# Optimization experiments

Measured on AMD Instinct MI355X. Metric: run time of the kernel, lower is better.

The kernel has to match this reference:

```python
"""One inference step of a 1-layer hybrid streaming encoder (parallel head groups:
chunked spatial-gating MLP + short gated convolution, then memory cross-attention,
then SwiGLU FFN; DeepNorm post-LayerNorm), run for two request groups sharing weights.

Inputs:
  x_prompt      (BATCH, SEQ, D_MODEL)            first SEQ frames of BATCH new streams
  x_sample      (DEC_BATCH, DEC_SEQ, D_MODEL)    next DEC_SEQ frames of DEC_BATCH running streams
  cache_mem_k   (DEPTH, DEC_BATCH, N_MEM, N_MEM_HEADS, MEM_HEAD_DIM)  memory keys (sample group)
  cache_mem_v   (DEPTH, DEC_BATCH, N_MEM, N_MEM_HEADS, MEM_HEAD_DIM)  memory values (sample group)
  state_conv    (DEPTH, DEC_BATCH, CONV_K-1, CONV_WIDTH)  last 2 gated conv-input rows
  mem_prompt    (BATCH, N_MEM, D_MODEL)          memory tokens of the prompt group
  weights (leading DEPTH axis).
Outputs (tuple):
  y_prompt         (BATCH, SEQ, D_MODEL)
  y_sample         (DEC_BATCH, DEC_SEQ, D_MODEL)
  mem_k_prompt     (DEPTH, BATCH, N_MEM, N_MEM_HEADS, MEM_HEAD_DIM)
  mem_v_prompt     (DEPTH, BATCH, N_MEM, N_MEM_HEADS, MEM_HEAD_DIM)
  conv_prompt      (DEPTH, BATCH, CONV_K-1, CONV_WIDTH)
  conv_sample      (DEPTH, DEC_BATCH, CONV_K-1, CONV_WIDTH)
  sgu_v_sample     (DEPTH, DEC_BATCH, DEC_SEQ, N_SGU_HEADS, SGU_HEAD_DIM)  normalised v rows
                   of the new (partial) 128-chunk opened at position PAST_LEN
"""
import jax, jax.numpy as jnp
from jax import lax
import numpy as np

D_MODEL = 1024
BATCH = 8
SEQ = 8192
DEPTH = 1
DEC_BATCH = 16
DEC_SEQ = 32

CHUNK = 64
SGU_CHUNK = 128
N_SGU_HEADS = 4
SGU_WIDTH = D_MODEL // 2
SGU_HEAD_DIM = SGU_WIDTH // N_SGU_HEADS
CONV_WIDTH = D_MODEL // 2
CONV_K = 3
MIX_WIDTH = SGU_WIDTH + CONV_WIDTH
IN_PROJ = 2 * SGU_WIDTH + 3 * CONV_WIDTH
N_MEM = 256
N_MEM_HEADS = 4
MEM_HEAD_DIM = D_MODEL // N_MEM_HEADS
D_FF = -(-8 * D_MODEL // (3 * 256)) * 256
ALPHA = (2.0 * DEPTH) ** 0.25
BETA = (8.0 * DEPTH) ** -0.25
LN_EPS = 1e-5


def _layernorm(x, g, b):
    xf = x.astype(jnp.float32)
    mu = jnp.mean(xf, axis=-1, keepdims=True)
    xc = xf - mu
    var = jnp.mean(jnp.square(xc), axis=-1, keepdims=True)
    return (xc * lax.rsqrt(var + LN_EPS) * g + b).astype(x.dtype)


def _chunk_mask(n):
    idx = jnp.arange(n) // CHUNK
    return idx[None, :] <= idx[:, None]


def _sgu_prompt(u, v, w_s, b_s):
    bsz, s = v.shape[0], v.shape[1]
    n = s // SGU_CHUNK
    w = jnp.where(_chunk_mask(SGU_CHUNK)[None], w_s, 0.0).astype(v.dtype)
    vc = v.reshape(bsz, n, SGU_CHUNK, N_SGU_HEADS, SGU_HEAD_DIM)
    mixed = jnp.einsum('hij,bnjhc->bnihc', w, vc) + b_s.T[None, None, :, :, None]
    return u * mixed.reshape(u.shape)


def _sgu_sample(u, v, w_s, b_s):
    t = v.shape[1]
    w = jnp.where(_chunk_mask(t)[None], w_s[:, :t, :t], 0.0).astype(v.dtype)
    mixed = jnp.einsum('hij,bjhc->bihc', w, v) + b_s[:, :t].T[None, :, :, None]
    return u * mixed


def _layer(x, conv_prev, mem_k, mem_v, sgu_fn,
           w_in, sgu_ln_g, sgu_ln_b, w_s, b_s, w_conv, w_out, ln_mix_g, ln_mix_b,
           w_q, w_mem_o, ln_mem_g, ln_mem_b,
           w_gate, w_up, w_down, ln_ffn_g, ln_ffn_b):
    bsz, s, _ = x.shape
    z = x @ w_in
    u, v, gb, gc, xin = jnp.split(
        z, np.cumsum([SGU_WIDTH, SGU_WIDTH, CONV_WIDTH, CONV_WIDTH]).tolist(), axis=-1)
    u = u.reshape(bsz, s, N_SGU_HEADS, SGU_HEAD_DIM)
    v = _layernorm(v.reshape(bsz, s, N_SGU_HEADS, SGU_HEAD_DIM), sgu_ln_g, sgu_ln_b)
    a_out = sgu_fn(u, v, w_s, b_s).reshape(bsz, s, SGU_WIDTH)
    cx = gc * xin
    cat = jnp.concatenate([conv_prev, cx], axis=1)
    conv = (cat[:, 0:s] * w_conv[0] + cat[:, 1:s + 1] * w_conv[1]
            + cat[:, 2:s + 2] * w_conv[2])
    conv_state = cat[:, -(CONV_K - 1):]
    b_out = gb * conv
    mix = jnp.concatenate([a_out, b_out], axis=-1) @ w_out
    x = _layernorm(ALPHA * x + mix, ln_mix_g, ln_mix_b)
    q = (x @ w_q).reshape(bsz, s, N_MEM_HEADS, MEM_HEAD_DIM)
    sc = jnp.einsum('bshd,bmhd->bhsm', q, mem_k).astype(jnp.float32) * (MEM_HEAD_DIM ** -0.5)
    p = jax.nn.softmax(sc, axis=-1).astype(x.dtype)
    o = jnp.einsum('bhsm,bmhd->bshd', p, mem_v).reshape(bsz, s, D_MODEL)
    x = _layernorm(ALPHA * x + o @ w_mem_o, ln_mem_g, ln_mem_b)
    f = (jax.nn.silu(x @ w_gate) * (x @ w_up)) @ w_down
    x = _layernorm(ALPHA * x + f, ln_ffn_g, ln_ffn_b)
    return x, conv_state, v


def setup_inputs(seed: int = 0) -> dict:
    key = jax.random.key(seed)
    ks = iter(jax.random.split(key, 40))
    nrm = lambda shape, scale: jax.random.normal(next(ks), shape, jnp.float32) * scale
    gain = lambda shape: 1.0 + nrm(shape, 0.01)
    L = DEPTH
    return {
        'x_prompt': nrm((BATCH, SEQ, D_MODEL), 1.0),
        'x_sample': nrm((DEC_BATCH, DEC_SEQ, D_MODEL), 1.0),
        'cache_mem_k': nrm((L, DEC_BATCH, N_MEM, N_MEM_HEADS, MEM_HEAD_DIM), 1.0),
        'cache_mem_v': nrm((L, DEC_BATCH, N_MEM, N_MEM_HEADS, MEM_HEAD_DIM), BETA),
        'state_conv': nrm((L, DEC_BATCH, CONV_K - 1, CONV_WIDTH), 1.0),
        'mem_prompt': nrm((BATCH, N_MEM, D_MODEL), 1.0),
        'w_in': nrm((L, D_MODEL, IN_PROJ), D_MODEL ** -0.5),
        'sgu_ln_g': gain((L, N_SGU_HEADS, SGU_HEAD_DIM)),
        'sgu_ln_b': nrm((L, N_SGU_HEADS, SGU_HEAD_DIM), 0.01),
        'w_s': nrm((L, N_SGU_HEADS, SGU_CHUNK, SGU_CHUNK), SGU_CHUNK ** -0.5),
        'b_s': gain((L, N_SGU_HEADS, SGU_CHUNK)),
        'w_conv': nrm((L, CONV_K, CONV_WIDTH), CONV_K ** -0.5),
        'w_out': nrm((L, MIX_WIDTH, D_MODEL), BETA * MIX_WIDTH ** -0.5),
        'ln_mix_g': gain((L, D_MODEL)),
        'ln_mix_b': nrm((L, D_MODEL), 0.01),
        'w_q': nrm((L, D_MODEL, D_MODEL), D_MODEL ** -0.5),
        'w_mem_k': nrm((L, D_MODEL, D_MODEL), D_MODEL ** -0.5),
        'w_mem_v': nrm((L, D_MODEL, D_MODEL), BETA * D_MODEL ** -0.5),
        'w_mem_o': nrm((L, D_MODEL, D_MODEL), BETA * D_MODEL ** -0.5),
        'ln_mem_g': gain((L, D_MODEL)),
        'ln_mem_b': nrm((L, D_MODEL), 0.01),
        'w_gate': nrm((L, D_MODEL, D_FF), D_MODEL ** -0.5),
        'w_up': nrm((L, D_MODEL, D_FF), D_MODEL ** -0.5),
        'w_down': nrm((L, D_FF, D_MODEL), BETA * D_FF ** -0.5),
        'ln_ffn_g': gain((L, D_MODEL)),
        'ln_ffn_b': nrm((L, D_MODEL), 0.01),
    }


def reference(x_prompt, x_sample, cache_mem_k, cache_mem_v, state_conv, mem_prompt,
              w_in, sgu_ln_g, sgu_ln_b, w_s, b_s, w_conv, w_out, ln_mix_g, ln_mix_b,
              w_q, w_mem_k, w_mem_v, w_mem_o, ln_mem_g, ln_mem_b,
              w_gate, w_up, w_down, ln_ffn_g, ln_ffn_b):
    hp, hs = x_prompt, x_sample
    bp = x_prompt.shape[0]
    mk_p, mv_p, cv_p, cv_s, sv_s = [], [], [], [], []
    for l in range(DEPTH):
        shared = (w_in[l], sgu_ln_g[l], sgu_ln_b[l], w_s[l], b_s[l], w_conv[l], w_out[l],
                  ln_mix_g[l], ln_mix_b[l], w_q[l], w_mem_o[l], ln_mem_g[l], ln_mem_b[l],
                  w_gate[l], w_up[l], w_down[l], ln_ffn_g[l], ln_ffn_b[l])
        mk = (mem_prompt @ w_mem_k[l]).reshape(bp, N_MEM, N_MEM_HEADS, MEM_HEAD_DIM)
        mv = (mem_prompt @ w_mem_v[l]).reshape(bp, N_MEM, N_MEM_HEADS, MEM_HEAD_DIM)
        pad = jnp.zeros((bp, CONV_K - 1, CONV_WIDTH), hp.dtype)
        hp, cp, _ = _layer(hp, pad, mk, mv, _sgu_prompt, *shared)
        hs, cs, vs = _layer(hs, state_conv[l], cache_mem_k[l], cache_mem_v[l], _sgu_sample, *shared)
        mk_p.append(mk); mv_p.append(mv); cv_p.append(cp); cv_s.append(cs); sv_s.append(vs)
    mem_k_prompt = jnp.stack(mk_p)
    mem_v_prompt = jnp.stack(mv_p)
    conv_prompt = jnp.stack(cv_p)
    conv_sample = jnp.stack(cv_s)
    sgu_v_sample = jnp.stack(sv_s)
    return (hp, hs, mem_k_prompt, mem_v_prompt, conv_prompt, conv_sample, sgu_v_sample)
```

## Files before the change

### kernel.hip

```cpp
#include <hip/hip_runtime.h>
#include <hip/hip_cooperative_groups.h>
#include <cstdio>
namespace cg = cooperative_groups;

#define LAS __attribute__((address_space(3)))
typedef unsigned short bf16_t;
typedef short bf16x8 __attribute__((ext_vector_type(8)));
typedef float f32x4 __attribute__((ext_vector_type(4)));
typedef unsigned u32x4 __attribute__((ext_vector_type(4)));
typedef unsigned u32x2 __attribute__((ext_vector_type(2)));

constexpr int TP = 65536, TS = 512, TT = TP + TS;
constexpr int DM = 1024, NZ = 2560, DFF = 2816;
constexpr float ALPHA = 1.189207115002721f;
constexpr float LN_EPS = 1e-5f;
constexpr float QSCALE = 0.0625f * 1.4426950408889634f;

constexpr size_t O_Y = 0, O_YS = 67108864, O_MK = 67633152, O_MV = 69730304, O_CP = 71827456, O_CS = 71835648, O_SV = 71852032;
constexpr size_t W_XB = 0, W_ZA = (size_t)TT * 1024 * 2, W_R2 = W_ZA + (size_t)TP * DFF * 2, W_RH = W_R2 + (size_t)TP * 1024 * 2, W_SM = W_RH + (size_t)TP * 1024 * 2;
constexpr size_t S_Z = W_SM, S_R2 = S_Z + (size_t)TS * NZ * 2, S_R3 = S_R2 + (size_t)TS * 1024 * 2, S_H = S_R3 + (size_t)TS * 1024 * 2, S_ACT = S_H + (size_t)TS * 1024 * 2, W_W = S_ACT + (size_t)TS * DFF * 2;
constexpr size_t W_WIN = W_W, W_WOUT = W_WIN + 5242880, W_WQ = W_WOUT + 2097152, W_WMO = W_WQ + 2097152, W_WMKV = W_WMO + 2097152,
                 W_WGU = W_WMKV + 4194304, W_WD = W_WGU + 11534336, W_MEMB = W_WD + 5767168, W_KB = W_MEMB + 4194304, W_VT = W_KB + 12582912,
                 W_WSB = W_VT + 12582912, W_ST = W_WSB + 131072  , W_CV = W_ST + 3 * (size_t)TT * 8  ,
                 W_WQS = W_CV + 2 * 1024 * 4 + 2 * 5632 * 4  , W_WGUS = W_WQS + 2097152, W_CNT = W_WGUS + 11534336  ,
                 W_END = W_CNT + (16 + 256 + 64) * 64;

struct Job { const float* src; bf16_t* dst; const float* rowscale; int lds_, ldd, tiles_c, tile_start, mode, pad; };
constexpr int NJOBS = 28;
struct Params {
    const float* in[26];
    float* out;
    unsigned char* ws;
    Job jobs[NJOBS];
    int total_tiles, pad;
};

__device__ __forceinline__ unsigned cvt_pk_bf16(float lo, float hi) { unsigned r; asm volatile("v_cvt_pk_bf16_f32 %0, %1, %2" : "=v"(r) : "v"(lo), "v"(hi)); return r; }
__device__ __forceinline__ float bf2f(unsigned short b) { return __uint_as_float(((unsigned)b) << 16); }
__device__ __forceinline__ float bflo(unsigned w) { return __uint_as_float(w << 16); }
__device__ __forceinline__ float bfhi(unsigned w) { return __uint_as_float(w & 0xffff0000u); }

constexpr int BM = 256, BK = 64, HALF = 128, HTB = HALF * BK * 2, STAGE_BYTES = 8 * HTB, NXCD = 8, WGM = 8;
__device__ __forceinline__ int lds_byte(int r, int c) { const int st = (r >> 4) * 2 + (c >> 5), rr = r & 15, cc = c & 31, ob = rr * 64 + cc * 2; return st * 1024 + (ob ^ (((ob >> 9) & 1) << 5)); }
__device__ __forceinline__ void stage_rc(int b, int& R, int& C) { const int st = b / 1024, sb = b % 1024, swz = sb ^ (((sb >> 9) & 1) << 5); R = (st >> 1) * 16 + swz / 64; C = (st & 1) * 32 + (swz % 64) / 2; }
__device__ __forceinline__ int perm32(int rho) { const int n = rho >> 4, i = rho & 15; return 8 * (i >> 2) + 4 * n + (i & 3); }

struct Unit { int pm, pn, kind; const char* a; const char* b; };

struct OrderMap {
    int nM, nN, nwg, G, c;
    __device__ __forceinline__ void init(int nM_, int nN_, int G_, int c_) { nM = nM_; nN = nN_; nwg = nM * nN; G = G_; c = c_; }
    __device__ __forceinline__ bool map(int L, int& pm, int& pn) const {
        if (L >= nwg) return false;
        int wgid = L; { const int q = nwg / NXCD, r = nwg % NXCD, xcd = wgid % NXCD, off = wgid / NXCD; wgid = (xcd < r ? xcd * (q + 1) : r * (q + 1) + (xcd - r) * q) + off; }
        const int nig = WGM * nN, gid = wgid / nig, fm = gid * WGM, gsz = (nM - fm) < WGM ? (nM - fm) : WGM;
        pm = fm + ((wgid % nig) % gsz); pn = (wgid % nig) / gsz; return true;
    }
};
struct OrderPlain {
    OrderMap o; const char* A; const char* B; size_t astep, bstep;
    __device__ __forceinline__ bool next(int i, Unit& u) const { if (!o.map(i * o.G + o.c, u.pm, u.pn)) return false; u.kind = 0; u.a = A + (size_t)u.pm * astep; u.b = B + (size_t)u.pn * bstep; return true; }
};
struct OrderZ {
    OrderMap o; const char* A; const char* B; const char* A2; const char* B2;
    __device__ __forceinline__ bool next(int i, Unit& u) const {
        const int L = i * o.G + o.c;
        if (o.map(L, u.pm, u.pn)) { u.kind = 0; u.a = A + (size_t)u.pm * (256 * 1024 * 2); u.b = B + (size_t)u.pn * (256 * 1024 * 2); return true; }
        const int L2 = L - o.nwg; if (L2 >= 64) return false;
        u.kind = 1; u.pm = L2 >> 3; u.pn = L2 & 7; u.a = A2 + (size_t)u.pm * (256 * 1024 * 2); u.b = B2 + (size_t)u.pn * (256 * 1024 * 2); return true;
    }
};
template <int MODE> struct OrderAttn {
    OrderMap o; const char* A; const char* B;
    __device__ __forceinline__ bool next(int i, Unit& u) const {
        if (!o.map(i * o.G + o.c, u.pm, u.pn)) return false; u.kind = 0;
        u.a = A + ((size_t)u.pm * 256 * 1024 + (size_t)u.pn * 256) * 2;
        u.b = MODE == 0 ? B + ((size_t)(u.pm >> 5) * 256 * 1024 + (size_t)u.pn * 256) * 2 : B + ((size_t)(u.pm >> 5) * 1024 + (size_t)u.pn * 256) * 256 * 2;
        return true;
    }
};

template <int N> struct OrderTeam {
    static constexpr int n = N; int nrt, w, pbase; const char* A; const char* B; size_t apanel, astep, bstep;
    __device__ __forceinline__ bool next(int i, Unit& u) const { if (i >= nrt) return false; const int L = i * 4 + w, pp = L / n, pn = L - pp * n; u.pm = pbase + pp; u.pn = pn; u.kind = 0;
        u.a = A + (size_t)u.pm * apanel + (size_t)pn * astep; u.b = B + (size_t)pn * bstep; return true; }
};
struct OrderKV {
    int G, c; const char* A2; const char* B2;
    __device__ __forceinline__ bool next(int i, Unit& u) const {
        const int L2 = i * G + c; if (L2 >= 64) return false;
        u.kind = 1; u.pm = L2 >> 3; u.pn = L2 & 7; u.a = A2 + (size_t)u.pm * (256 * 1024 * 2); u.b = B2 + (size_t)u.pn * (256 * 1024 * 2); return true;
    }
};

template <class Epi, class Sched>
__device__ __forceinline__ void gemm_phase(LAS unsigned char* lds, const int K, const int lda, const int ldb, const Sched& S, const Epi& E) {
    int tid = threadIdx.x; asm volatile("" : "+v"(tid));
    const int wid = __builtin_amdgcn_readfirstlane(tid >> 6), lane = tid & 63, wr = wid >> 2, wc = wid & 3, fr = lane & 15, fq = lane >> 4;
    const int nt = K / BK;
    unsigned voffA[2], voffB[2];
#pragma unroll
    for (int i = 0; i < 2; ++i) { int R, C; stage_rc(tid * 16 + i * 8192, R, C); const int Rb = (R & ~31) + perm32(R & 31);
        voffA[i] = (unsigned)(R * lda + C) * 2u; voffB[i] = (unsigned)(Rb * ldb + C) * 2u; }
    const size_t kstep = (size_t)(BK * 2);
    const size_t hstepA = (size_t)HALF * lda * 2, hstepB = (size_t)HALF * ldb * 2;
    const unsigned ldsw = (unsigned)wid * 1024u;
    const int aoff = lds_byte(wr * 64 + fr, fq * 8), boff = lds_byte(wc * 32 + fr, fq * 8);
#define PG8_SA(b, h) (((b) * 2 + (h)) * HTB)
#define PG8_SB(b, h) ((4 + (b) * 2 + (h)) * HTB)
#define PG8_STAGE(bufoff, gbase, voff) do { _Pragma("unroll") for (int _i = 0; _i < 2; ++_i) \
        __builtin_amdgcn_global_load_lds((const unsigned*)((const char*)(gbase) + (voff)[_i]), (LAS unsigned*)(lds + (bufoff) + ldsw + _i * 8192), 16, 0, 0); } while (0)
#define PG8_LDA(dst, b, h) do { _Pragma("unroll") for (int m = 0; m < 4; ++m) _Pragma("unroll") for (int k = 0; k < 2; ++k) dst[m][k] = *(const LAS bf16x8*)(lds + PG8_SA(b, h) + aoff + m * 2048 + k * 1024); } while (0)
#define PG8_LDB(dst, b, h) do { _Pragma("unroll") for (int n = 0; n < 2; ++n) _Pragma("unroll") for (int k = 0; k < 2; ++k) dst[n][k] = *(const LAS bf16x8*)(lds + PG8_SB(b, h) + boff + n * 2048 + k * 1024); } while (0)
#define PG8_MMA(ai, bj, At, Bt) do { __builtin_amdgcn_s_setprio(1); _Pragma("unroll") for (int m = 0; m < 4; ++m) _Pragma("unroll") for (int n = 0; n < 2; ++n) _Pragma("unroll") for (int k = 0; k < 2; ++k) \
        acc[ai][bj][m][n] = __builtin_amdgcn_mfma_f32_16x16x32_bf16(Bt[n][k], At[m][k], acc[ai][bj][m][n], 0, 0, 0); __builtin_amdgcn_s_setprio(0); } while (0)
#define PG8_WAIT_V(n) asm volatile("s_waitcnt vmcnt(" #n ")" ::: "memory")
#define PG8_WAIT_L(n) asm volatile("s_waitcnt lgkmcnt(" #n ")" ::: "memory")
#define PG8_BAR __builtin_amdgcn_s_barrier()
#define PG8_SCHED __builtin_amdgcn_sched_barrier(0)
    Unit cur, nxt; int ui = 0;
    if (!S.next(0, cur)) return;
    f32x4 acc[2][2][4][2];
#pragma unroll
    for (int a = 0; a < 2; ++a)
#pragma unroll
        for (int b = 0; b < 2; ++b)
#pragma unroll
            for (int m = 0; m < 4; ++m)
#pragma unroll
                for (int n = 0; n < 2; ++n) acc[a][b][m][n] = (f32x4){0.f, 0.f, 0.f, 0.f};
    bf16x8 At[4][2], B0[2][2], B1[2][2];
    const char* cA = cur.a; const char* cB = cur.b;
    E.prefetch(cur, lds, tid, 0);
    PG8_STAGE(PG8_SB(0, 0), cB, voffB); PG8_STAGE(PG8_SA(0, 0), cA, voffA); PG8_STAGE(PG8_SB(0, 1), cB + hstepB, voffB); PG8_STAGE(PG8_SA(0, 1), cA + hstepA, voffA);
    if (wr == 1) PG8_BAR;
    PG8_WAIT_V(4); PG8_BAR;
    PG8_STAGE(PG8_SB(1, 0), cB + kstep, voffB); PG8_STAGE(PG8_SA(1, 0), cA + kstep, voffA); PG8_STAGE(PG8_SB(1, 1), cB + hstepB + kstep, voffB);
    PG8_WAIT_V(6); PG8_BAR;
    for (;;) {
        const bool has_next = S.next(ui + 1, nxt);
        const char* nA = has_next ? nxt.a : cA; const char* nB = has_next ? nxt.b : cB;
        if (has_next) E.prefetch(nxt, lds, tid, (ui + 1) & 1);
        for (int t = 0; t < nt; t += 2) {
            const bool last = (t == nt - 2);
            const char* a1 = cA + (size_t)(t + 1) * kstep;
            const char* a2 = last ? nA : cA + (size_t)(t + 2) * kstep; const char* b2 = last ? nB : cB + (size_t)(t + 2) * kstep;
            const char* a3 = a2 + kstep; const char* b3 = b2 + kstep;
            PG8_LDB(B0, 0, 0); PG8_SCHED; PG8_LDA(At, 0, 0); PG8_STAGE(PG8_SA(1, 1), a1 + hstepA, voffA);
            PG8_WAIT_L(8); PG8_BAR; PG8_WAIT_L(0); PG8_MMA(0, 0, At, B0); PG8_BAR; PG8_SCHED;
            PG8_LDB(B1, 0, 1); PG8_STAGE(PG8_SB(0, 0), b2, voffB);
            PG8_BAR; PG8_WAIT_L(0); PG8_MMA(0, 1, At, B1); PG8_BAR;
            PG8_LDA(At, 0, 1); PG8_STAGE(PG8_SA(0, 0), a2, voffA);
            PG8_BAR; PG8_WAIT_L(0); PG8_MMA(1, 0, At, B0); PG8_BAR; PG8_SCHED;
            PG8_STAGE(PG8_SB(0, 1), b2 + hstepB, voffB);
            PG8_WAIT_V(6); PG8_BAR; PG8_MMA(1, 1, At, B1); PG8_BAR;
            PG8_LDB(B0, 1, 0); PG8_SCHED; PG8_LDA(At, 1, 0); PG8_STAGE(PG8_SA(0, 1), a2 + hstepA, voffA);
            PG8_WAIT_L(8); PG8_BAR; PG8_WAIT_L(0); PG8_MMA(0, 0, At, B0); PG8_BAR; PG8_SCHED;
            PG8_LDB(B1, 1, 1); PG8_STAGE(PG8_SB(1, 0), b3, voffB);
            PG8_BAR; PG8_WAIT_L(0); PG8_MMA(0, 1, At, B1); PG8_BAR;
            PG8_LDA(At, 1, 1); PG8_STAGE(PG8_SA(1, 0), a3, voffA);
            PG8_BAR; PG8_WAIT_L(0); PG8_MMA(1, 0, At, B0); PG8_BAR; PG8_SCHED;
            PG8_STAGE(PG8_SB(1, 1), b3 + hstepB, voffB);
            PG8_WAIT_V(6); PG8_BAR; PG8_MMA(1, 1, At, B1); PG8_BAR;
        }
        E(acc, cur, wr, wc, fr, fq, lds, ui & 1);
        if (!has_next) break;
#pragma unroll
        for (int a = 0; a < 2; ++a)
#pragma unroll
            for (int b = 0; b < 2; ++b)
#pragma unroll
                for (int m = 0; m < 4; ++m)
#pragma unroll
                    for (int n = 0; n < 2; ++n) acc[a][b][m][n] = (f32x4){0.f, 0.f, 0.f, 0.f};
        cur = nxt; cA = nA; cB = nB; ++ui;
    }
    PG8_WAIT_V(0);
    if (wr == 0) PG8_BAR;
    PG8_BAR;
#undef PG8_SA
#undef PG8_SB
#undef PG8_STAGE
#undef PG8_LDA
#undef PG8_LDB
#undef PG8_MMA
#undef PG8_WAIT_V
#undef PG8_WAIT_L
#undef PG8_SCHED
}

#define EPI_ARGS f32x4 (&acc)[2][2][4][2], const Unit& u, int wr, int wc, int fr, int fq, LAS unsigned char* lds, int pb
#define EPI_NOPF __device__ __forceinline__ void prefetch(const Unit&, LAS unsigned char*, int, int) const {}
constexpr int X_RMS = STAGE_BYTES, X_ROWS = STAGE_BYTES + 8192  , X_VEC = STAGE_BYTES + 16384  ;
#define EPI_LOOP_AM _Pragma("unroll") for (int ai = 0; ai < 2; ++ai) _Pragma("unroll") for (int m = 0; m < 4; ++m)

__device__ __forceinline__ u32x4 pack8(const f32x4 a, const f32x4 b, const float s) {
    u32x4 w; w.x = cvt_pk_bf16(a[0] * s, a[1] * s); w.y = cvt_pk_bf16(a[2] * s, a[3] * s); w.z = cvt_pk_bf16(b[0] * s, b[1] * s); w.w = cvt_pk_bf16(b[2] * s, b[3] * s); return w;
}
struct EpiBf16 {
    EPI_NOPF
    bf16_t* O; int ldc; float scale;
    __device__ __forceinline__ void operator()(EPI_ARGS) const {
        const int row0 = u.pm * BM + wr * 64 + fr, col0 = u.pn * BM + wc * 32 + 8 * fq;
        EPI_LOOP_AM { bf16_t* rowp = O + (size_t)(row0 + ai * HALF + m * 16) * ldc + col0;
#pragma unroll
            for (int bj = 0; bj < 2; ++bj) *(u32x4*)(rowp + bj * HALF) = pack8(acc[ai][bj][m][0], acc[ai][bj][m][1], scale); }
    }
};
struct EpiZ {
    EPI_NOPF
    bf16_t* Z; float* outk; float* outv; bf16_t* kb; bf16_t* vt;
    __device__ __forceinline__ void operator()(EPI_ARGS) const {
        const int row0 = u.pm * BM + wr * 64 + fr, col0 = u.pn * BM + wc * 32 + 8 * fq;
        if (u.kind == 0) {
            EPI_LOOP_AM { bf16_t* rowp = Z + (size_t)(row0 + ai * HALF + m * 16) * NZ + col0;
#pragma unroll
                for (int bj = 0; bj < 2; ++bj) *(u32x4*)(rowp + bj * HALF) = pack8(acc[ai][bj][m][0], acc[ai][bj][m][1], 1.0f); }
        } else if (u.pn < 4) {
            EPI_LOOP_AM { const size_t off = (size_t)(row0 + ai * HALF + m * 16) * 1024 + col0;
#pragma unroll
                for (int bj = 0; bj < 2; ++bj) { *(f32x4*)(outk + off + bj * HALF) = acc[ai][bj][m][0]; *(f32x4*)(outk + off + bj * HALF + 4) = acc[ai][bj][m][1];
                    *(u32x4*)(kb + off + bj * HALF) = pack8(acc[ai][bj][m][0], acc[ai][bj][m][1], 1.0f); } }
        } else {
            EPI_LOOP_AM { const int row = row0 + ai * HALF + m * 16, b = row >> 8, mm = row & 255; const size_t off = (size_t)row * 1024 + (col0 - 1024);
#pragma unroll
                for (int bj = 0; bj < 2; ++bj) { *(f32x4*)(outv + off + bj * HALF) = acc[ai][bj][m][0]; *(f32x4*)(outv + off + bj * HALF + 4) = acc[ai][bj][m][1];
                    const u32x4 w = pack8(acc[ai][bj][m][0], acc[ai][bj][m][1], 1.0f);
                    bf16_t* vp = vt + ((size_t)b * 1024 + (col0 - 1024) + bj * HALF) * 256 + mm;
                    vp[0 * 256] = (bf16_t)(w.x & 0xffff); vp[1 * 256] = (bf16_t)(w.x >> 16); vp[2 * 256] = (bf16_t)(w.y & 0xffff); vp[3 * 256] = (bf16_t)(w.y >> 16);
                    vp[4 * 256] = (bf16_t)(w.z & 0xffff); vp[5 * 256] = (bf16_t)(w.z >> 16); vp[6 * 256] = (bf16_t)(w.w & 0xffff); vp[7 * 256] = (bf16_t)(w.w >> 16); } }
        }
    }
};
__device__ __forceinline__ void row_mu_rstd(const float* st, int row, float& mu, float& rstd) {
    const float s = st[(size_t)row * 2], q = st[(size_t)row * 2 + 1]; mu = s * (1.0f / 1024.0f); rstd = rsqrtf(fmaxf(q * (1.0f / 1024.0f) - mu * mu, 0.f) + LN_EPS);
}
__device__ __forceinline__ void unpack8(const u32x4 w, f32x4& a, f32x4& b) { a = (f32x4){bflo(w.x), bfhi(w.x), bflo(w.y), bfhi(w.y)}; b = (f32x4){bflo(w.z), bfhi(w.z), bflo(w.w), bfhi(w.w)}; }
__device__ __forceinline__ void stat8(const f32x4 a, const f32x4 b, float& sm, float& sq) {
    sm = ((a[0] + a[1]) + (a[2] + a[3])) + ((b[0] + b[1]) + (b[2] + b[3]));
    sq = ((a[0] * a[0] + a[1] * a[1]) + (a[2] * a[2] + a[3] * a[3])) + ((b[0] * b[0] + b[1] * b[1]) + (b[2] * b[2] + b[3] * b[3]));
    sm += __shfl_xor(sm, 16); sm += __shfl_xor(sm, 32); sq += __shfl_xor(sq, 16); sq += __shfl_xor(sq, 32);
}
struct EpiRes1 {
    EPI_NOPF
    const float* base; bf16_t* H; float* st;
    __device__ __forceinline__ void operator()(EPI_ARGS) const {
        const int row0 = u.pm * BM + wr * 64 + fr, col0 = u.pn * BM + wc * 32 + 8 * fq;
#pragma unroll
        for (int bj = 0; bj < 2; ++bj)
#pragma unroll
            for (int ai = 0; ai < 2; ++ai) {
                f32x4 x0[4], x1[4];
#pragma unroll
                for (int m = 0; m < 4; ++m) { const size_t off = (size_t)(row0 + ai * HALF + m * 16) * 1024 + col0 + bj * HALF; x0[m] = *(const f32x4*)(base + off); x1[m] = *(const f32x4*)(base + off + 4); }
#pragma unroll
                for (int m = 0; m < 4; ++m) { const int row = row0 + ai * HALF + m * 16; const size_t off = (size_t)row * 1024 + col0 + bj * HALF;
                    const u32x4 w = pack8(x0[m] * ALPHA + acc[ai][bj][m][0], x1[m] * ALPHA + acc[ai][bj][m][1], 1.0f);
                    *(u32x4*)(H + off) = w;
                    f32x4 h0, h1; unpack8(w, h0, h1); float sm, sq; stat8(h0, h1, sm, sq);
                    if (fq == 0) { unsafeAtomicAdd(st + (size_t)row * 2, sm); unsafeAtomicAdd(st + (size_t)row * 2 + 1, sq); } }
                asm volatile("" ::: "memory"); }
    }
};
template <bool FINAL> struct EpiRes2 {
    EPI_NOPF
    bf16_t* H; float* Yout; const float* sp; const float* gp; const float* bp; float* sn;
    __device__ __forceinline__ void operator()(EPI_ARGS) const {
        const int row0 = u.pm * BM + wr * 64 + fr, col0 = u.pn * BM + wc * 32 + 8 * fq;
        typedef float f32x2 __attribute__((ext_vector_type(2)));
        float mu[2][4], rstd[2][4]; u32x4 hw[4];
#pragma unroll
        for (int m = 0; m < 4; ++m) hw[m] = *(const u32x4*)(H + (size_t)(row0 + m * 16) * 1024 + col0);
        EPI_LOOP_AM { const f32x2 t_ = *(const LAS f32x2*)(lds + X_ROWS + ((u.pm & 3) * 256 + ai * HALF + wr * 64 + m * 16 + fr) * 8); mu[ai][m] = t_.x; rstd[ai][m] = t_.y; }
#pragma unroll
        for (int bj = 0; bj < 2; ++bj) {
            const f32x4 gp0 = *(const f32x4*)(gp + col0 + bj * HALF), gp1 = *(const f32x4*)(gp + col0 + bj * HALF + 4), bp0 = *(const f32x4*)(bp + col0 + bj * HALF), bp1 = *(const f32x4*)(bp + col0 + bj * HALF + 4);
#pragma unroll
            for (int ai = 0; ai < 2; ++ai) {
                if (bj + ai > 0) {
#pragma unroll
                    for (int m = 0; m < 4; ++m) hw[m] = *(const u32x4*)(H + (size_t)(row0 + ai * HALF + m * 16) * 1024 + col0 + bj * HALF); }
#pragma unroll
                for (int m = 0; m < 4; ++m) { const int row = row0 + ai * HALF + m * 16; const size_t off = (size_t)row * 1024 + col0 + bj * HALF;
                    f32x4 a, b; unpack8(hw[m], a, b);
                    f32x4 h0 = ((a - mu[ai][m]) * rstd[ai][m] * gp0 + bp0) * ALPHA + acc[ai][bj][m][0], h1 = ((b - mu[ai][m]) * rstd[ai][m] * gp1 + bp1) * ALPHA + acc[ai][bj][m][1];
                    if (FINAL) { *(f32x4*)(Yout + off) = h0; *(f32x4*)(Yout + off + 4) = h1; }
                    else { const u32x4 w = pack8(h0, h1, 1.0f); *(u32x4*)(H + off) = w; unpack8(w, h0, h1); }
                    float sm, sq; stat8(h0, h1, sm, sq);
                    if (fq == 0) { unsafeAtomicAdd(sn + (size_t)row * 2, sm); unsafeAtomicAdd(sn + (size_t)row * 2 + 1, sq); } }
                asm volatile("" ::: "memory"); }
        }
    }
};
struct EpiFoldBf16 {
    bf16_t* O; const float* G; const float* Bc; float scale;
    __device__ __forceinline__ void prefetch(const Unit& u, LAS unsigned char* lds, int tid, int pb) const {
        const float* src = (tid < 256 ? G : Bc - 256) + u.pn * BM + tid;
        __builtin_amdgcn_global_load_lds((const unsigned*)src, (LAS unsigned*)(lds + X_VEC + pb * 2048 + (tid >> 6) * 256), 4, 0, 0);
    }
    __device__ __forceinline__ void operator()(EPI_ARGS) const {
        typedef float f32x2 __attribute__((ext_vector_type(2)));
        const int row0 = u.pm * BM + wr * 64 + fr, col0 = u.pn * BM + wc * 32 + 8 * fq;
        const LAS float* vec = (const LAS float*)(lds + X_VEC + pb * 2048) + wc * 32 + 8 * fq;
        f32x4 Gv[2][2], Bv[2][2];
#pragma unroll
        for (int bj = 0; bj < 2; ++bj)
#pragma unroll
            for (int n = 0; n < 2; ++n) { Gv[bj][n] = *(const LAS f32x4*)(vec + bj * HALF + 4 * n); Bv[bj][n] = *(const LAS f32x4*)(vec + 256 + bj * HALF + 4 * n); }
#pragma unroll
        for (int ai = 0; ai < 2; ++ai) {
#pragma unroll
            for (int m = 0; m < 4; ++m) { const int row = row0 + ai * HALF + m * 16;
                const f32x2 t_ = *(const LAS f32x2*)(lds + X_ROWS + ((u.pm & 3) * 256 + ai * HALF + wr * 64 + m * 16 + fr) * 8); const float m_ = t_.x, rs_ = t_.y;
#pragma unroll
                for (int bj = 0; bj < 2; ++bj) { const f32x4 a = (acc[ai][bj][m][0] - Gv[bj][0] * m_) * rs_ + Bv[bj][0], b = (acc[ai][bj][m][1] - Gv[bj][1] * m_) * rs_ + Bv[bj][1];
                    *(u32x4*)(O + (size_t)row * 1024 + col0 + bj * HALF) = pack8(a, b, scale); } }
            asm volatile("" ::: "memory"); }
    }
};
struct EpiSwiglu {
    bf16_t* act; const float* G; const float* Bc;
    __device__ __forceinline__ void prefetch(const Unit& u, LAS unsigned char* lds, int tid, int pb) const {
        const float* src = (tid < 256 ? G : Bc - 256) + u.pn * BM + tid;
        __builtin_amdgcn_global_load_lds((const unsigned*)src, (LAS unsigned*)(lds + X_VEC + pb * 2048 + (tid >> 6) * 256), 4, 0, 0);
    }
    __device__ __forceinline__ void operator()(EPI_ARGS) const {
        typedef float f32x2 __attribute__((ext_vector_type(2)));
        const int row0 = u.pm * BM + wr * 64 + fr, col0 = u.pn * HALF + wc * 32 + 8 * fq;
        const LAS float* vec = (const LAS float*)(lds + X_VEC + pb * 2048) + wc * 32 + 8 * fq;
        f32x4 Gg[2], Bg[2], Gu[2], Bu[2];
#pragma unroll
        for (int n = 0; n < 2; ++n) { Gg[n] = *(const LAS f32x4*)(vec + 4 * n); Bg[n] = *(const LAS f32x4*)(vec + 256 + 4 * n); Gu[n] = *(const LAS f32x4*)(vec + HALF + 4 * n); Bu[n] = *(const LAS f32x4*)(vec + 256 + HALF + 4 * n); }
#pragma unroll
        for (int ai = 0; ai < 2; ++ai) {
#pragma unroll
            for (int m = 0; m < 4; ++m) { const int row = row0 + ai * HALF + m * 16; f32x4 r[2];
                const f32x2 t_ = *(const LAS f32x2*)(lds + X_ROWS + ((u.pm & 3) * 256 + ai * HALF + wr * 64 + m * 16 + fr) * 8); const float m_ = t_.x, rs_ = t_.y;
#pragma unroll
                for (int n = 0; n < 2; ++n) { const f32x4 gv = (acc[ai][0][m][n] - Gg[n] * m_) * rs_ + Bg[n], uv = (acc[ai][1][m][n] - Gu[n] * m_) * rs_ + Bu[n];
#pragma unroll
                    for (int j = 0; j < 4; ++j) r[n][j] = gv[j] * uv[j] * __builtin_amdgcn_rcpf(1.0f + __builtin_amdgcn_exp2f(-1.4426950408889634f * gv[j])); }
                *(u32x4*)(act + (size_t)row * DFF + col0) = pack8(r[0], r[1], 1.0f); }
            asm volatile("" ::: "memory"); }
    }
};
struct EpiSoftmax {
    EPI_NOPF
    bf16_t* P;
    __device__ __forceinline__ void operator()(EPI_ARGS) const {
        typedef float f32x2 __attribute__((ext_vector_type(2)));
        LAS f32x2* RMS = (LAS f32x2*)(lds + STAGE_BYTES);
        EPI_LOOP_AM { float v = -3.0e38f;
#pragma unroll
            for (int bj = 0; bj < 2; ++bj)
#pragma unroll
                for (int n = 0; n < 2; ++n) { const f32x4 x = acc[ai][bj][m][n]; v = fmaxf(v, fmaxf(fmaxf(x[0], x[1]), fmaxf(x[2], x[3]))); }
            v = fmaxf(v, __shfl_xor(v, 16)); v = fmaxf(v, __shfl_xor(v, 32));
            float s = 0.f;
#pragma unroll
            for (int bj = 0; bj < 2; ++bj)
#pragma unroll
                for (int n = 0; n < 2; ++n) { f32x4 x = acc[ai][bj][m][n];
#pragma unroll
                    for (int j = 0; j < 4; ++j) x[j] = __builtin_amdgcn_exp2f(x[j] - v);
                    acc[ai][bj][m][n] = x; s += (x[0] + x[1]) + (x[2] + x[3]); }
            s += __shfl_xor(s, 16); s += __shfl_xor(s, 32);
            if (fq == 0) RMS[(ai * HALF + wr * 64 + m * 16 + fr) * 4 + wc] = (f32x2){v, s};
            asm volatile("" ::: "memory"); }
        asm volatile("s_waitcnt lgkmcnt(0)" ::: "memory"); __builtin_amdgcn_s_barrier(); asm volatile("" ::: "memory");
        const int row0 = u.pm * BM + wr * 64 + fr, col0 = u.pn * BM + wc * 32 + 8 * fq;
        EPI_LOOP_AM { const LAS f32x4* rp = (const LAS f32x4*)(RMS + (ai * HALF + wr * 64 + m * 16 + fr) * 4);
            const f32x4 p0 = rp[0], p1 = rp[1];
            const float M = fmaxf(fmaxf(p0[0], p0[2]), fmaxf(p1[0], p1[2]));
            const float tot = (p0[1] * __builtin_amdgcn_exp2f(p0[0] - M) + p0[3] * __builtin_amdgcn_exp2f(p0[2] - M)) + (p1[1] * __builtin_amdgcn_exp2f(p1[0] - M) + p1[3] * __builtin_amdgcn_exp2f(p1[2] - M));
            const float mo = wc == 0 ? p0[0] : (wc == 1 ? p0[2] : (wc == 2 ? p1[0] : p1[2]));
            const float inv = __builtin_amdgcn_exp2f(mo - M) / tot;
            bf16_t* rowp = P + (size_t)(row0 + ai * HALF + m * 16) * 1024 + col0;
#pragma unroll
            for (int bj = 0; bj < 2; ++bj) *(u32x4*)(rowp + bj * HALF) = pack8(acc[ai][bj][m][0], acc[ai][bj][m][1], inv);
            asm volatile("" ::: "memory"); }
    }
};

template <bool DUAL, class AP, class BP, class F>
__device__ __forceinline__ void small_gemm(LAS unsigned char* lds, const int nrt, const int ncg, const int K, const int lda, const int ldb, const AP aptr, const BP bptr, const F f) {
    int tid = threadIdx.x; asm volatile("" : "+v"(tid));
    const int lane = tid & 63, wid = __builtin_amdgcn_readfirstlane(tid >> 6), fr = lane & 15, fq = lane >> 4;
    const int grp = wid >> 2, sub = wid & 3;
    const int ntask = nrt * ncg, ksl = K >> 2;
    constexpr int NACC = DUAL ? 8 : 4;
    LAS f32x4* red = (LAS f32x4*)lds + grp * (3 * NACC * 64);
    for (int t0 = blockIdx.x * 2; t0 < ntask; t0 += gridDim.x * 2) {
        const bool act = t0 + grp < ntask; const int task = act ? t0 + grp : ntask - 1;
        const int rt = task % nrt, cg = task / nrt;
        f32x4 acc[4], acc2[4];
#pragma unroll
        for (int ct = 0; ct < 4; ++ct) { acc[ct] = (f32x4){0.f, 0.f, 0.f, 0.f}; acc2[ct] = (f32x4){0.f, 0.f, 0.f, 0.f}; }
        const bf16_t* ap = aptr(rt, cg) + (size_t)fr * lda + fq * 8 + sub * ksl;
        const bf16_t* bp[4];
#pragma unroll
        for (int ct = 0; ct < 4; ++ct) bp[ct] = bptr(rt, cg, ct) + (size_t)fr * ldb + fq * 8 + sub * ksl;
#pragma unroll 2
        for (int k0 = 0; k0 < ksl; k0 += 32) {
            const bf16x8 a = *(const bf16x8*)(ap + k0);
#pragma unroll
            for (int ct = 0; ct < 4; ++ct) { const bf16x8 b = *(const bf16x8*)(bp[ct] + k0); acc[ct] = __builtin_amdgcn_mfma_f32_16x16x32_bf16(b, a, acc[ct], 0, 0, 0);
                if (DUAL) { const bf16x8 b2 = *(const bf16x8*)(bp[ct] + (size_t)128 * ldb + k0); acc2[ct] = __builtin_amdgcn_mfma_f32_16x16x32_bf16(b2, a, acc2[ct], 0, 0, 0); } }
        }
        if (sub != 0) {
#pragma unroll
            for (int ct = 0; ct < 4; ++ct) { red[((sub - 1) * NACC + ct) * 64 + lane] = acc[ct]; if (DUAL) red[((sub - 1) * NACC + 4 + ct) * 64 + lane] = acc2[ct]; }
        }
        __syncthreads();
        if (act && sub == 0) {
#pragma unroll
            for (int w = 0; w < 3; ++w)
#pragma unroll
                for (int ct = 0; ct < 4; ++ct) { acc[ct] += red[(w * NACC + ct) * 64 + lane]; if (DUAL) acc2[ct] += red[(w * NACC + 4 + ct) * 64 + lane]; }
#pragma unroll
            for (int ct = 0; ct < 4; ++ct) f(rt * 16 + fr, cg * 64 + ct * 16 + fq * 4, acc[ct], acc2[ct]);
        }
        __syncthreads();
    }
}
__device__ __forceinline__ void colvec(const bf16_t* WS, const bf16_t* WT, int nrows, const float* b, float* G, float* Bc) {
    int tid = threadIdx.x; asm volatile("" : "+v"(tid));
    const int lane = tid & 63, wid = tid >> 6;
    for (int r = blockIdx.x * 8 + wid; r < nrows; r += gridDim.x * 8) {
        float sg = 0.f, sb = 0.f;
#pragma unroll
        for (int h = 0; h < 2; ++h) { const int k = h * 512 + lane * 8; const u32x4 w = *(const u32x4*)(WT + (size_t)r * 1024 + k), ws_ = *(const u32x4*)(WS + (size_t)r * 1024 + k);
            const f32x4 ba = *(const f32x4*)(b + k), bb = *(const f32x4*)(b + k + 4);
            sg += ((bflo(ws_.x) + bfhi(ws_.x)) + (bflo(ws_.y) + bfhi(ws_.y))) + ((bflo(ws_.z) + bfhi(ws_.z)) + (bflo(ws_.w) + bfhi(ws_.w)));
            sb += (bflo(w.x) * ba[0] + bfhi(w.x) * ba[1]) + (bflo(w.y) * ba[2] + bfhi(w.y) * ba[3]) + (bflo(w.z) * bb[0] + bfhi(w.z) * bb[1]) + (bflo(w.w) * bb[2] + bfhi(w.w) * bb[3]); }
#pragma unroll
        for (int o = 32; o >= 1; o >>= 1) { sg += __shfl_xor(sg, o); sb += __shfl_xor(sb, o); }
        if (lane == 0) { G[r] = sg; Bc[r] = sb; }
    }
}

__device__ __forceinline__ void cvt_rows(const float* src, bf16_t* dst, size_t n8, size_t t0, size_t nth) {
    size_t i = t0;
    for (; i + 3 * nth < n8; i += 4 * nth) {
        f32x4 a[4], b[4];
#pragma unroll
        for (int q = 0; q < 4; ++q) { a[q] = *(const f32x4*)(src + (i + q * nth) * 8); b[q] = *(const f32x4*)(src + (i + q * nth) * 8 + 4); }
#pragma unroll
        for (int q = 0; q < 4; ++q) *(u32x4*)(dst + (i + q * nth) * 8) = pack8(a[q], b[q], 1.0f);
    }
    for (; i < n8; i += nth) { const f32x4 a = *(const f32x4*)(src + i * 8), b = *(const f32x4*)(src + i * 8 + 4); *(u32x4*)(dst + i * 8) = pack8(a, b, 1.0f); }
}
__device__ __forceinline__ void phase_prep(const Params& p, LAS unsigned char* lds) {
    int tid = threadIdx.x; asm volatile("" : "+v"(tid));
    const size_t t0 = (size_t)blockIdx.x * 512 + tid, nth = (size_t)gridDim.x * 512;
    unsigned char* ws = p.ws;
    { unsigned* cn = (unsigned*)(ws + W_CNT); for (size_t i = t0; i < (16 + 256 + 64) * 16; i += nth) cn[i] = 0u; }
    { f32x4* st = (f32x4*)(ws + W_ST); for (size_t i = t0; i < (size_t)3 * TT * 2 / 4; i += nth) st[i] = (f32x4){0.f, 0.f, 0.f, 0.f}; }
    LAS bf16_t* tile = (LAS bf16_t*)lds;
    const int t = tid, r = t >> 3, cs = (t & 7) * 8;
    for (int tl0 = blockIdx.x * 4; tl0 < p.total_tiles; tl0 += gridDim.x * 4) {
        int j = 0;
#pragma unroll 1
        for (int k = 1; k < NJOBS; ++k) if (tl0 >= p.jobs[k].tile_start) j = k;
        const int lt0 = tl0 - p.jobs[j].tile_start, tc_n = p.jobs[j].tiles_c, mode = p.jobs[j].mode, ldsrc = p.jobs[j].lds_, ldd = p.jobs[j].ldd;
        const float* src = p.jobs[j].src; bf16_t* dst = p.jobs[j].dst; const float* rs = p.jobs[j].rowscale;
        f32x4 a[4], b[4];
#pragma unroll
        for (int q = 0; q < 4; ++q) { const int lt = lt0 + q, tr = lt / tc_n, tc = lt % tc_n;
            const float* sp = src + (size_t)(tr * 64 + r) * ldsrc + tc * 64 + cs;
            a[q] = *(const f32x4*)sp; b[q] = *(const f32x4*)(sp + 4);
            if (rs) { const float sc_ = rs[tr * 64 + r]; a[q] *= sc_; b[q] *= sc_; } }
#pragma unroll
        for (int q = 0; q < 4; ++q) *(LAS u32x4*)(tile + q * 4608 + r * 72 + cs) = pack8(a[q], b[q], 1.0f);
        __syncthreads();
#pragma unroll
        for (int q = 0; q < 4; ++q) { const int lt = lt0 + q, tr = lt / tc_n, tc = lt % tc_n;
            unsigned short e[8];
#pragma unroll
            for (int k = 0; k < 8; ++k) e[k] = tile[q * 4608 + (cs + k) * 72 + r];
            u32x4 w; w.x = e[0] | ((unsigned)e[1] << 16); w.y = e[2] | ((unsigned)e[3] << 16); w.z = e[4] | ((unsigned)e[5] << 16); w.w = e[6] | ((unsigned)e[7] << 16);
            const int sc = tc * 64 + r;
            const int drow = mode == 0 ? sc : ((sc >> 7) * 256 + (sc & 127) + (mode == 2 ? 128 : 0));
            *(u32x4*)(dst + (size_t)drow * ldd + tr * 64 + cs) = w; }
        __syncthreads();
    }
    bf16_t* xb = (bf16_t*)(ws + W_XB);
    cvt_rows(p.in[0], xb, (size_t)TP * 1024 / 8, t0, nth);
    cvt_rows(p.in[1], xb + (size_t)TP * 1024, (size_t)TS * 1024 / 8, t0, nth);
    cvt_rows(p.in[5], (bf16_t*)(ws + W_MEMB), (size_t)2048 * 1024 / 8, t0, nth);
    cvt_rows(p.in[2], (bf16_t*)(ws + W_KB) + (size_t)8 * 256 * 1024, (size_t)16 * 256 * 1024 / 8, t0, nth);
    { bf16_t* wsb = (bf16_t*)(ws + W_WSB); const float* w_s = p.in[9];
      for (size_t i = t0; i < 65536; i += nth) { const int ii = (int)((i >> 7) & 127), jj = (int)(i & 127); const float v = ((jj >> 6) <= (ii >> 6)) ? w_s[i] : 0.f; wsb[i] = (bf16_t)(cvt_pk_bf16(v, 0.f) & 0xffff); } }
}

struct SguW { const bf16_t* WSB; const float* lng; const float* lnb; const float* b_s; const float* w_conv; };
__device__ __forceinline__ void sgu_tile(LAS unsigned char* lds, const int t, const SguW& W, const bf16_t* Zt, const bf16_t* zm2, const float* st2, bf16_t* MCt, const int h, const int nvalid, float* sv_out, float* cs_out) {
    LAS bf16_t* vT = (LAS bf16_t*)lds;
    const int lane = t & 63, wid = t >> 6, fr = lane & 15, fq = lane >> 4;
    const int j = t >> 2, cseg = (t & 3) * 32;
    u32x4 vw[4];
    if (j < nvalid) {
#pragma unroll
        for (int q = 0; q < 4; ++q) vw[q] = *(const u32x4*)(Zt + (size_t)j * NZ + 512 + h * 128 + cseg + q * 8);
    }
    const int csg = t & 15, rg = t >> 4, j0 = h * 128 + csg * 8, rl0 = rg * 4;
    u32x4 gcw[6], xiw[6], gbw[4]; f32x4 sa[2][2];
    const bool cact = rl0 < nvalid;
    if (cact) {
#pragma unroll
        for (int rr = 0; rr < 6; ++rr) { const int rl = rl0 - 2 + rr;
            const bf16_t* zp = rl >= 0 ? Zt + (size_t)rl * NZ + j0 : (zm2 ? zm2 + (size_t)(rl + 2) * NZ + j0 : nullptr);
            if (zp) { gcw[rr] = *(const u32x4*)(zp + 1536); xiw[rr] = *(const u32x4*)(zp + 2048); }
            else { gcw[rr] = (u32x4){0u, 0u, 0u, 0u}; xiw[rr] = (u32x4){0u, 0u, 0u, 0u}; } }
#pragma unroll
        for (int rr = 0; rr < 4; ++rr) gbw[rr] = *(const u32x4*)(Zt + (size_t)(rl0 + rr) * NZ + 1024 + j0);
        if (st2 && rl0 == 0) {
#pragma unroll
            for (int rr = 0; rr < 2; ++rr) { sa[rr][0] = *(const f32x4*)(st2 + rr * 512 + j0); sa[rr][1] = *(const f32x4*)(st2 + rr * 512 + j0 + 4); } }
    }
    const bool mact = wid * 16 < nvalid;
    const int mi = wid * 16 + fr;
    u32x2 uw[8];
    if (mact) {
#pragma unroll
        for (int ct = 0; ct < 8; ++ct) uw[ct] = *(const u32x2*)(Zt + (size_t)mi * NZ + h * 128 + fq * 4 + ct * 16);
    }
    if (j < nvalid) {
        float v[32];
#pragma unroll
        for (int q = 0; q < 4; ++q) { const u32x4 w = vw[q];
            v[q * 8 + 0] = bflo(w.x); v[q * 8 + 1] = bfhi(w.x); v[q * 8 + 2] = bflo(w.y); v[q * 8 + 3] = bfhi(w.y); v[q * 8 + 4] = bflo(w.z); v[q * 8 + 5] = bfhi(w.z); v[q * 8 + 6] = bflo(w.w); v[q * 8 + 7] = bfhi(w.w); }
        float s = 0.f;
#pragma unroll
        for (int k = 0; k < 32; ++k) s += v[k];
        s += __shfl_xor(s, 1); s += __shfl_xor(s, 2);
        const float mu = s * (1.0f / 128.0f); float q2 = 0.f;
#pragma unroll
        for (int k = 0; k < 32; ++k) { const float d = v[k] - mu; q2 += d * d; }
        q2 += __shfl_xor(q2, 1); q2 += __shfl_xor(q2, 2);
        const float rstd = rsqrtf(q2 * (1.0f / 128.0f) + LN_EPS);
#pragma unroll
        for (int k = 0; k < 32; ++k) v[k] = (v[k] - mu) * rstd * W.lng[h * 128 + cseg + k] + W.lnb[h * 128 + cseg + k];
        if (sv_out) { float* sv = sv_out + ((size_t)j * 4 + h) * 128 + cseg;
#pragma unroll
            for (int q = 0; q < 8; ++q) *(f32x4*)(sv + q * 4) = (f32x4){v[q * 4], v[q * 4 + 1], v[q * 4 + 2], v[q * 4 + 3]}; }
#pragma unroll
        for (int k = 0; k < 32; k += 2) { const unsigned w = cvt_pk_bf16(v[k], v[k + 1]); vT[(cseg + k) * 136 + j] = (bf16_t)(w & 0xffff); vT[(cseg + k + 1) * 136 + j] = (bf16_t)(w >> 16); }
    } else {
#pragma unroll
        for (int k = 0; k < 32; ++k) vT[(cseg + k) * 136 + j] = 0;
    }
    if (cact) {
        float w0[8], w1[8], w2[8];
#pragma unroll
        for (int q = 0; q < 2; ++q) { const f32x4 a = *(const f32x4*)(W.w_conv + j0 + q * 4), b = *(const f32x4*)(W.w_conv + 512 + j0 + q * 4), c = *(const f32x4*)(W.w_conv + 1024 + j0 + q * 4);
#pragma unroll
            for (int k = 0; k < 4; ++k) { w0[q * 4 + k] = a[k]; w1[q * 4 + k] = b[k]; w2[q * 4 + k] = c[k]; } }
        float cx[6][8];
#pragma unroll
        for (int rr = 0; rr < 6; ++rr) { const u32x4 gc = gcw[rr], xi = xiw[rr];
            cx[rr][0] = bflo(gc.x) * bflo(xi.x); cx[rr][1] = bfhi(gc.x) * bfhi(xi.x); cx[rr][2] = bflo(gc.y) * bflo(xi.y); cx[rr][3] = bfhi(gc.y) * bfhi(xi.y);
            cx[rr][4] = bflo(gc.z) * bflo(xi.z); cx[rr][5] = bfhi(gc.z) * bfhi(xi.z); cx[rr][6] = bflo(gc.w) * bflo(xi.w); cx[rr][7] = bfhi(gc.w) * bfhi(xi.w); }
        if (st2 && rl0 == 0) {
#pragma unroll
            for (int rr = 0; rr < 2; ++rr)
#pragma unroll
                for (int k = 0; k < 4; ++k) { cx[rr][k] = sa[rr][0][k]; cx[rr][4 + k] = sa[rr][1][k]; } }
#pragma unroll
        for (int rr = 0; rr < 4; ++rr) { const u32x4 gb = gbw[rr];
            const float g[8] = {bflo(gb.x), bfhi(gb.x), bflo(gb.y), bfhi(gb.y), bflo(gb.z), bfhi(gb.z), bflo(gb.w), bfhi(gb.w)}; float o[8];
#pragma unroll
            for (int k = 0; k < 8; ++k) o[k] = g[k] * (cx[rr][k] * w0[k] + cx[rr + 1][k] * w1[k] + cx[rr + 2][k] * w2[k]);
            u32x4 w; w.x = cvt_pk_bf16(o[0], o[1]); w.y = cvt_pk_bf16(o[2], o[3]); w.z = cvt_pk_bf16(o[4], o[5]); w.w = cvt_pk_bf16(o[6], o[7]);
            *(u32x4*)(MCt + (size_t)(rl0 + rr) * 1024 + 512 + j0) = w; }
        if (cs_out && rl0 + 4 == nvalid) {
#pragma unroll
            for (int q = 0; q < 2; ++q) { *(f32x4*)(cs_out + j0 + q * 4) = (f32x4){cx[4][q * 4], cx[4][q * 4 + 1], cx[4][q * 4 + 2], cx[4][q * 4 + 3]};
                *(f32x4*)(cs_out + 512 + j0 + q * 4) = (f32x4){cx[5][q * 4], cx[5][q * 4 + 1], cx[5][q * 4 + 2], cx[5][q * 4 + 3]}; }
        }
    }
    __syncthreads();
    if (mact) {
        f32x4 acc[8];
#pragma unroll
        for (int ct = 0; ct < 8; ++ct) acc[ct] = (f32x4){0.f, 0.f, 0.f, 0.f};
        const int nks = (wid < 4) ? 2 : 4;
        const bf16_t* wp = W.WSB + ((size_t)h * 128 + mi) * 128 + fq * 8;
        for (int ks = 0; ks < nks; ++ks) {
            const bf16x8 a = *(const bf16x8*)(wp + ks * 32);
#pragma unroll
            for (int ct = 0; ct < 8; ++ct) { const bf16x8 b = *(const LAS bf16x8*)(vT + (ct * 16 + fr) * 136 + ks * 32 + fq * 8); acc[ct] = __builtin_amdgcn_mfma_f32_16x16x32_bf16(b, a, acc[ct], 0, 0, 0); }
        }
        const float bs = W.b_s[h * 128 + mi];
        bf16_t* op = MCt + (size_t)mi * 1024 + h * 128 + fq * 4;
#pragma unroll
        for (int ct = 0; ct < 8; ++ct) { u32x2 o; o.x = cvt_pk_bf16(bflo(uw[ct].x) * (acc[ct][0] + bs), bfhi(uw[ct].x) * (acc[ct][1] + bs)); o.y = cvt_pk_bf16(bflo(uw[ct].y) * (acc[ct][2] + bs), bfhi(uw[ct].y) * (acc[ct][3] + bs));
            *(u32x2*)(op + ct * 16) = o; }
    }
    __syncthreads();
}

__device__ __forceinline__ void ln_apply_rows(float* X, const float* st, const float* g, const float* b, const int row0, const int nrows, const int t) {
    const int cgi = t & 255, rsel = t >> 8;
    const f32x4 gv = *(const f32x4*)(g + cgi * 4), bv = *(const f32x4*)(b + cgi * 4);
    for (int r = rsel; r < nrows; r += 8) {
        f32x4 v[4]; float mu[4], rs[4];
#pragma unroll
        for (int q = 0; q < 4; ++q) { const int row = row0 + r + 2 * q; if (r + 2 * q < nrows) { v[q] = *(const f32x4*)(X + (size_t)row * 1024 + cgi * 4); row_mu_rstd(st, row, mu[q], rs[q]); } }
#pragma unroll
        for (int q = 0; q < 4; ++q) { const int row = row0 + r + 2 * q; if (r + 2 * q < nrows) *(f32x4*)(X + (size_t)row * 1024 + cgi * 4) = (v[q] - mu[q]) * rs[q] * gv + bv; }
    }
}

__device__ __forceinline__ void sample_scores(const bf16_t* Q, const bf16_t* KB, bf16_t* P, LAS unsigned char* lds) {
    typedef float f32x2 __attribute__((ext_vector_type(2)));
    int tid = threadIdx.x; asm volatile("" : "+v"(tid));
    const int lane = tid & 63, wid = tid >> 6, fr = lane & 15, fq = lane >> 4;
    if (blockIdx.x >= 128) return;
    LAS f32x2* RMS = (LAS f32x2*)lds;
    const int task = blockIdx.x, b = task >> 3, h = (task >> 1) & 3, rt = task & 1;
    const int row = b * 32 + rt * 16 + fr;
    const bf16_t* qp = Q + (size_t)row * 1024 + h * 256 + fq * 8;
    const bf16_t* kp = KB + ((size_t)(8 + b) * 256 + wid * 32 + fr) * 1024 + h * 256 + fq * 8;
    f32x4 acc[2] = {(f32x4){0.f, 0.f, 0.f, 0.f}, (f32x4){0.f, 0.f, 0.f, 0.f}};
#pragma unroll
    for (int k = 0; k < 8; ++k) { const bf16x8 qf = *(const bf16x8*)(qp + k * 32);
#pragma unroll
        for (int mt = 0; mt < 2; ++mt) { const bf16x8 kf = *(const bf16x8*)(kp + (size_t)mt * 16 * 1024 + k * 32); acc[mt] = __builtin_amdgcn_mfma_f32_16x16x32_bf16(kf, qf, acc[mt], 0, 0, 0); } }
    float mx = fmaxf(fmaxf(fmaxf(acc[0][0], acc[0][1]), fmaxf(acc[0][2], acc[0][3])), fmaxf(fmaxf(acc[1][0], acc[1][1]), fmaxf(acc[1][2], acc[1][3])));
    mx = fmaxf(mx, __shfl_xor(mx, 16)); mx = fmaxf(mx, __shfl_xor(mx, 32));
    float sm = 0.f;
#pragma unroll
    for (int mt = 0; mt < 2; ++mt)
#pragma unroll
        for (int j = 0; j < 4; ++j) { acc[mt][j] = __builtin_amdgcn_exp2f(acc[mt][j] - mx); sm += acc[mt][j]; }
    sm += __shfl_xor(sm, 16); sm += __shfl_xor(sm, 32);
    if (fq == 0) RMS[fr * 8 + wid] = (f32x2){mx, sm};
    __syncthreads();
    float M = -3.0e38f, tot = 0.f;
#pragma unroll
    for (int w = 0; w < 8; ++w) M = fmaxf(M, RMS[fr * 8 + w].x);
#pragma unroll
    for (int w = 0; w < 8; ++w) { const f32x2 v = RMS[fr * 8 + w]; tot += v.y * __builtin_amdgcn_exp2f(v.x - M); }
    const float inv = __builtin_amdgcn_exp2f(mx - M) / tot;
    bf16_t* pp = P + (size_t)row * 1024 + h * 256 + wid * 32 + fq * 4;
#pragma unroll
    for (int mt = 0; mt < 2; ++mt) { u32x2 w; w.x = cvt_pk_bf16(acc[mt][0] * inv, acc[mt][1] * inv); w.y = cvt_pk_bf16(acc[mt][2] * inv, acc[mt][3] * inv); *(u32x2*)(pp + mt * 16) = w; }
    __syncthreads();
}

#ifndef SM_WOUT
#define SM_WOUT 1
#endif
#ifndef SM_WQ
#define SM_WQ 1
#endif
#ifndef SM_WMO
#define SM_WMO 1
#endif
#ifndef SM_GU
#define SM_GU 1
#endif
#ifndef SM_DOWN
#define SM_DOWN 1
#endif
#ifndef SM_S
#define SM_S 1
#endif
#ifndef SM_PV
#define SM_PV 1
#endif
#ifndef SM_Z
#define SM_Z 1
#endif
__device__ __forceinline__ void signal_cnt(unsigned* cnt) {
    __syncthreads();
    if (threadIdx.x == 0) { __builtin_amdgcn_fence(__ATOMIC_RELEASE, "agent"); __hip_atomic_fetch_add(cnt, 1u, __ATOMIC_RELAXED, __HIP_MEMORY_SCOPE_AGENT); }
}
__device__ __forceinline__ void wait_cnt(unsigned* cnt, unsigned n) {
    if (threadIdx.x == 0) { while (__hip_atomic_load(cnt, __ATOMIC_RELAXED, __HIP_MEMORY_SCOPE_AGENT) < n) __builtin_amdgcn_s_sleep(8); }
    __syncthreads();
    __builtin_amdgcn_fence(__ATOMIC_ACQUIRE, "agent");
}
#define SG_A(base, ld) [=](int rt, int) { return (base) + (size_t)(rt * 16) * (ld); }
#define SG_B(base, ld) [=](int, int cg_, int ct) { return (base) + (size_t)(cg_ * 64 + ct * 16) * (ld); }
#define STAT_ADD(ST, row, h) do { unsafeAtomicAdd((ST) + (size_t)(row) * 2, (h[0] + h[1]) + (h[2] + h[3])); unsafeAtomicAdd((ST) + (size_t)(row) * 2 + 1, (h[0] * h[0] + h[1] * h[1]) + (h[2] * h[2] + h[3] * h[3])); } while (0)
__device__ __forceinline__ void fill_rowstats(LAS unsigned char* lds, const float* st, const int row0, const int t) {
    typedef float f32x2 __attribute__((ext_vector_type(2)));
#pragma unroll
    for (int q = 0; q < 2; ++q) { float mu, rstd; row_mu_rstd(st, row0 + t + q * 512, mu, rstd); *(LAS f32x2*)(lds + X_ROWS + (t + q * 512) * 8) = (f32x2){mu, rstd}; }
    __syncthreads();
}
__device__ __forceinline__ unsigned char* opaque_uniform(unsigned char* q) {
    unsigned lo = (unsigned)(unsigned long long)q, hi = (unsigned)((unsigned long long)q >> 32); asm volatile("" : "+v"(lo), "+v"(hi));
    lo = __builtin_amdgcn_readfirstlane(lo); hi = __builtin_amdgcn_readfirstlane(hi); return (unsigned char*)(((unsigned long long)hi << 32) | lo);
}
#define FRESH unsigned char* ws = opaque_uniform(p.ws)
#define Y (p.out)
#define XB ((bf16_t*)(ws + W_XB))
#define KB ((bf16_t*)(ws + W_KB))
#define VT ((bf16_t*)(ws + W_VT))
#define ST1 ((float*)(ws + W_ST))
#define ST2 ((float*)(ws + W_ST) + (size_t)TT * 2)
#define ST3 ((float*)(ws + W_ST) + (size_t)TT * 4)
#define GQ ((float*)(ws + W_CV))
#define BQ ((float*)(ws + W_CV) + 1024)
#define GGU ((float*)(ws + W_CV) + 2048)
#define BGU ((float*)(ws + W_CV) + 2048 + 5632)
#define g_mix (p.in[13])
#define b_mix (p.in[14])
#define g_mem (p.in[19])
#define b_mem (p.in[20])
#define CNT ((unsigned*)(ws + W_CNT))
#define ZF ((unsigned*)(ws + W_CNT) + 16 * 16)
#define sZ ((bf16_t*)(ws + S_Z))
#define sR2 ((bf16_t*)(ws + S_R2))
#define sR3 ((bf16_t*)(ws + S_R3))
#define sH ((bf16_t*)(ws + S_H))
#define sACT ((bf16_t*)(ws + S_ACT))
#define SW_INIT SguW SW; SW.WSB = (const bf16_t*)(ws + W_WSB); SW.lng = p.in[7]; SW.lnb = p.in[8]; SW.b_s = p.in[10]; SW.w_conv = p.in[11]
#define ZA ((bf16_t*)(ws + W_ZA))
#define TB ((unsigned*)(ws + W_CNT) + (16 + 256) * 16)
#define R2 ((bf16_t*)(ws + W_R2))
#define RH ((bf16_t*)(ws + W_RH))
__global__ void __launch_bounds__(512, 2) fwd_megakernel(Params p) {
    extern __shared__ __attribute__((aligned(16))) unsigned char shm[];
    LAS unsigned char* lds = (LAS unsigned char*)shm;
    cg::grid_group grid = cg::this_grid();
    const int G = (int)gridDim.x, c = (int)blockIdx.x;

    phase_prep(p, lds);
    grid.sync();
    { FRESH; OrderKV S; S.G = G; S.c = c; S.A2 = (const char*)(ws + W_MEMB); S.B2 = (const char*)(ws + W_WMKV);
      EpiZ E; E.Z = nullptr; E.outk = p.out + O_MK; E.outv = p.out + O_MV; E.kb = KB; E.vt = VT;
      gemm_phase(lds, 1024, 1024, 1024, S, E);
      const bf16_t* A = XB + (size_t)TP * 1024; const bf16_t* Bt = (const bf16_t*)(ws + W_WIN);
      small_gemm<false>(lds, 32, 40, 1024, 1024, 1024, SG_A(A, 1024), SG_B(Bt, 1024),
          [=](int r, int col, const f32x4 v, const f32x4) { u32x2 w; w.x = cvt_pk_bf16(v[0], v[1]); w.y = cvt_pk_bf16(v[2], v[3]); *(u32x2*)(sZ + (size_t)r * NZ + col) = w; });
      colvec((const bf16_t*)(ws + W_WQS), (const bf16_t*)(ws + W_WQ), 1024, b_mix, GQ, BQ);
      colvec((const bf16_t*)(ws + W_WGUS), (const bf16_t*)(ws + W_WGU), 5632, b_mem, GGU, BGU); }
    grid.sync();

    const int tx = c & 7, tw = (c >> 3) & 3, T = tx * 8 + (c >> 5), pb4 = 4 * T, bb = T >> 3;
    const int pm = pb4 + tw;
    int tid = threadIdx.x; asm volatile("" : "+v"(tid));
    int tbk = 0;
#define TEAM_BAR() do { FRESH; ++tbk; __syncthreads(); if (threadIdx.x == 0) { __builtin_amdgcn_fence(__ATOMIC_RELEASE, "agent"); unsigned* tb_ = TB + 16 * T; __hip_atomic_fetch_add(tb_, 1u, __ATOMIC_RELAXED, __HIP_MEMORY_SCOPE_AGENT); \
        while (__hip_atomic_load(tb_, __ATOMIC_RELAXED, __HIP_MEMORY_SCOPE_AGENT) < 4u * (unsigned)tbk) __builtin_amdgcn_s_sleep(2); } __syncthreads(); __builtin_amdgcn_fence(__ATOMIC_ACQUIRE, "agent"); } while (0)
    { FRESH; OrderTeam<10> S; { int n_ = 10; asm volatile("" : "+v"(n_)); S.nrt = __builtin_amdgcn_readfirstlane(n_); } S.w = tw; S.pbase = pb4; S.A = (const char*)XB; S.B = (const char*)(ws + W_WIN); S.apanel = 256 * 1024 * 2; S.astep = 0; S.bstep = 256 * 1024 * 2;
      EpiZ E; E.Z = ZA; E.outk = nullptr; E.outv = nullptr; E.kb = nullptr; E.vt = nullptr;
      if (SM_Z) gemm_phase(lds, 1024, 1024, 1024, S, E); }
    TEAM_BAR();
    if (threadIdx.x == 0) { FRESH; __hip_atomic_store(ZF + 16 * pm, 1u, __ATOMIC_RELAXED, __HIP_MEMORY_SCOPE_AGENT); }
    if (c < 64) { FRESH; SW_INIT; const int sb = c >> 2, sh = c & 3;
        sgu_tile(lds, tid, SW, sZ + (size_t)sb * 32 * NZ, nullptr, p.in[4] + (size_t)sb * 1024, sR2 + (size_t)sb * 32 * 1024, sh, 32, p.out + O_SV + (size_t)sb * 32 * 512, p.out + O_CS + (size_t)sb * 1024);
        signal_cnt(CNT + 16 * 0); }
    { FRESH; SW_INIT; const bool halo = (pm & 31) != 0;
      if (halo && tw == 0) wait_cnt(ZF + 16 * (pm - 1), 1u);
      const bf16_t* Zp = ZA + (size_t)pm * 256 * NZ; bf16_t* Mp = R2 + (size_t)pm * 256 * 1024;
      for (int tl = 0; tl < 8; ++tl) { const int blk = tl >> 2, h = tl & 3;
          const bf16_t* Zt = Zp + (size_t)blk * 128 * NZ;
          sgu_tile(lds, tid, SW, Zt, (blk || halo) ? Zt - 2 * NZ : nullptr, nullptr, Mp + (size_t)blk * 128 * 1024, h, 128, nullptr, (blk == 1 && (pm & 31) == 31) ? p.out + O_CP + (size_t)bb * 1024 : nullptr); } }
    TEAM_BAR();
    { FRESH; wait_cnt(CNT + 16 * 0, 64u);
      const bf16_t* Bt = (const bf16_t*)(ws + W_WOUT); const float* xs = p.in[1];
      small_gemm<false>(lds, 32, 16, 1024, 1024, 1024, SG_A(sR2, 1024), SG_B(Bt, 1024),
          [=](int r, int col, const f32x4 v, const f32x4) { const size_t off = (size_t)r * 1024 + col; const f32x4 hh = *(const f32x4*)(xs + off) * ALPHA + v;
              u32x2 w; w.x = cvt_pk_bf16(hh[0], hh[1]); w.y = cvt_pk_bf16(hh[2], hh[3]); *(u32x2*)(sH + off) = w; const f32x4 h = (f32x4){bflo(w.x), bfhi(w.x), bflo(w.y), bfhi(w.y)}; STAT_ADD(ST1, TP + r, h); });
      signal_cnt(CNT + 16 * 1); }
    { FRESH; OrderTeam<4> S; { int n_ = 4; asm volatile("" : "+v"(n_)); S.nrt = __builtin_amdgcn_readfirstlane(n_); } S.w = tw; S.pbase = pb4; S.A = (const char*)R2; S.B = (const char*)(ws + W_WOUT); S.apanel = 256 * 1024 * 2; S.astep = 0; S.bstep = 256 * 1024 * 2;
      EpiRes1 E; E.base = p.in[0]; E.H = RH; E.st = ST1;
      if (SM_WOUT) gemm_phase(lds, 1024, 1024, 1024, S, E); }
    TEAM_BAR();
    { FRESH; wait_cnt(CNT + 16 * 1, 256u);
      const bf16_t* Bt = (const bf16_t*)(ws + W_WQS);
      small_gemm<false>(lds, 32, 16, 1024, 1024, 1024, SG_A(sH, 1024), SG_B(Bt, 1024),
          [=](int r, int col, const f32x4 v, const f32x4) { float mu, rstd; row_mu_rstd(ST1, TP + r, mu, rstd); const f32x4 q = ((v - *(const f32x4*)(GQ + col) * mu) * rstd + *(const f32x4*)(BQ + col)) * QSCALE;
              u32x2 w; w.x = cvt_pk_bf16(q[0], q[1]); w.y = cvt_pk_bf16(q[2], q[3]); *(u32x2*)(sR2 + (size_t)r * 1024 + col) = w; });
      signal_cnt(CNT + 16 * 2); }
    { FRESH; OrderTeam<4> S; { int n_ = 4; asm volatile("" : "+v"(n_)); S.nrt = __builtin_amdgcn_readfirstlane(n_); } S.w = tw; S.pbase = pb4; S.A = (const char*)RH; S.B = (const char*)(ws + W_WQS); S.apanel = 256 * 1024 * 2; S.astep = 0; S.bstep = 256 * 1024 * 2;
      fill_rowstats(lds, ST1, pb4 * 256, tid);
      EpiFoldBf16 E; E.O = R2; E.G = GQ; E.Bc = BQ; E.scale = QSCALE;
      if (SM_WQ) gemm_phase(lds, 1024, 1024, 1024, S, E); }
    { FRESH; wait_cnt(CNT + 16 * 2, 256u);
      if (c < 128) { sample_scores(sR2, KB, sR3, lds); signal_cnt(CNT + 16 * 3); } }
    { FRESH; OrderTeam<4> S; { int n_ = 4; asm volatile("" : "+v"(n_)); S.nrt = __builtin_amdgcn_readfirstlane(n_); } S.w = tw; S.pbase = pb4; S.A = (const char*)R2; S.B = (const char*)(KB + (size_t)bb * 256 * 1024); S.apanel = 256 * 1024 * 2; S.astep = 512; S.bstep = 512;
      EpiSoftmax E; E.P = XB;
      int K_ = 256; asm volatile("" : "+v"(K_)); K_ = __builtin_amdgcn_readfirstlane(K_);
      if (SM_S) gemm_phase(lds, K_, 1024, 1024, S, E); }
    { FRESH; wait_cnt(CNT + 16 * 3, 128u);
      const bf16_t* vt = VT;
      small_gemm<false>(lds, 32, 16, 256, 1024, 256, [=](int rt, int cg_) { return sR3 + (size_t)(rt * 16) * 1024 + (cg_ >> 2) * 256; },
          [=](int rt, int cg_, int ct) { return vt + ((size_t)(8 + (rt >> 1)) * 1024 + cg_ * 64 + ct * 16) * 256; },
          [=](int r, int col, const f32x4 v, const f32x4) { u32x2 w; w.x = cvt_pk_bf16(v[0], v[1]); w.y = cvt_pk_bf16(v[2], v[3]); *(u32x2*)(sR2 + (size_t)r * 1024 + col) = w; });
      signal_cnt(CNT + 16 * 4); }
    { FRESH; OrderTeam<4> S; { int n_ = 4; asm volatile("" : "+v"(n_)); S.nrt = __builtin_amdgcn_readfirstlane(n_); } S.w = tw; S.pbase = pb4; S.A = (const char*)XB; S.B = (const char*)(VT + (size_t)bb * 1024 * 256); S.apanel = 256 * 1024 * 2; S.astep = 512; S.bstep = (size_t)256 * 256 * 2;
      EpiBf16 E; E.O = R2; E.ldc = 1024; E.scale = 1.0f;
      if (SM_PV) gemm_phase(lds, 256, 1024, 256, S, E); }
    TEAM_BAR();
    { FRESH; wait_cnt(CNT + 16 * 4, 256u);
      const bf16_t* Bt = (const bf16_t*)(ws + W_WMO);
      small_gemm<false>(lds, 32, 16, 1024, 1024, 1024, SG_A(sR2, 1024), SG_B(Bt, 1024),
          [=](int r, int col, const f32x4 v, const f32x4) { const size_t off = (size_t)r * 1024 + col; float mu, rstd; row_mu_rstd(ST1, TP + r, mu, rstd);
              const u32x2 hw = *(const u32x2*)(sH + off); const f32x4 h1 = (f32x4){bflo(hw.x), bfhi(hw.x), bflo(hw.y), bfhi(hw.y)};
              const f32x4 hh = ((h1 - mu) * rstd * *(const f32x4*)(g_mix + col) + *(const f32x4*)(b_mix + col)) * ALPHA + v;
              u32x2 w; w.x = cvt_pk_bf16(hh[0], hh[1]); w.y = cvt_pk_bf16(hh[2], hh[3]); *(u32x2*)(sH + off) = w; const f32x4 h = (f32x4){bflo(w.x), bfhi(w.x), bflo(w.y), bfhi(w.y)}; STAT_ADD(ST2, TP + r, h); });
      signal_cnt(CNT + 16 * 5); }
    { FRESH; OrderTeam<4> S; { int n_ = 4; asm volatile("" : "+v"(n_)); S.nrt = __builtin_amdgcn_readfirstlane(n_); } S.w = tw; S.pbase = pb4; S.A = (const char*)R2; S.B = (const char*)(ws + W_WMO); S.apanel = 256 * 1024 * 2; S.astep = 0; S.bstep = 256 * 1024 * 2;
      fill_rowstats(lds, ST1, pb4 * 256, tid);
      EpiRes2<false> E; E.H = RH; E.Yout = nullptr; E.sp = ST1; E.gp = g_mix; E.bp = b_mix; E.sn = ST2;
      if (SM_WMO) gemm_phase(lds, 1024, 1024, 1024, S, E); }
    TEAM_BAR();
    { FRESH; wait_cnt(CNT + 16 * 5, 256u);
      const bf16_t* Bt = (const bf16_t*)(ws + W_WGUS);
      small_gemm<true>(lds, 32, 44, 1024, 1024, 1024, SG_A(sH, 1024),
          [=](int, int cg_, int ct) { const int col = cg_ * 64 + ct * 16; return Bt + (size_t)((col >> 7) * 256 + (col & 127)) * 1024; },
          [=](int r, int col, const f32x4 ga, const f32x4 ua) { float mu, rstd; row_mu_rstd(ST2, TP + r, mu, rstd); const int gc = (col >> 7) * 256 + (col & 127);
              const f32x4 g = (ga - *(const f32x4*)(GGU + gc) * mu) * rstd + *(const f32x4*)(BGU + gc), uu = (ua - *(const f32x4*)(GGU + gc + 128) * mu) * rstd + *(const f32x4*)(BGU + gc + 128); float o[4];
#pragma unroll
              for (int j = 0; j < 4; ++j) o[j] = g[j] * uu[j] * __builtin_amdgcn_rcpf(1.0f + __builtin_amdgcn_exp2f(-1.4426950408889634f * g[j]));
              u32x2 w; w.x = cvt_pk_bf16(o[0], o[1]); w.y = cvt_pk_bf16(o[2], o[3]); *(u32x2*)(sACT + (size_t)r * DFF + col) = w; });
      signal_cnt(CNT + 16 * 6); }
    { FRESH; OrderTeam<22> S; { int n_ = 22; asm volatile("" : "+v"(n_)); S.nrt = __builtin_amdgcn_readfirstlane(n_); } S.w = tw; S.pbase = pb4; S.A = (const char*)RH; S.B = (const char*)(ws + W_WGUS); S.apanel = 256 * 1024 * 2; S.astep = 0; S.bstep = 256 * 1024 * 2;
      fill_rowstats(lds, ST2, pb4 * 256, tid);
      EpiSwiglu E; E.act = ZA; E.G = GGU; E.Bc = BGU;
      if (SM_GU) gemm_phase(lds, 1024, 1024, 1024, S, E); }
    TEAM_BAR();
    { FRESH; wait_cnt(CNT + 16 * 6, 256u);
      const bf16_t* Bt = (const bf16_t*)(ws + W_WD);
      small_gemm<false>(lds, 32, 16, DFF, DFF, DFF, SG_A(sACT, DFF), SG_B(Bt, DFF),
          [=](int r, int col, const f32x4 v, const f32x4) { const size_t off = (size_t)r * 1024 + col; float mu, rstd; row_mu_rstd(ST2, TP + r, mu, rstd);
              const u32x2 hw = *(const u32x2*)(sH + off); const f32x4 h2 = (f32x4){bflo(hw.x), bfhi(hw.x), bflo(hw.y), bfhi(hw.y)};
              const f32x4 h = ((h2 - mu) * rstd * *(const f32x4*)(g_mem + col) + *(const f32x4*)(b_mem + col)) * ALPHA + v; *(f32x4*)(Y + (size_t)TP * 1024 + off) = h; STAT_ADD(ST3, TP + r, h); });
      signal_cnt(CNT + 16 * 7); }
    { FRESH; OrderTeam<4> S; { int n_ = 4; asm volatile("" : "+v"(n_)); S.nrt = __builtin_amdgcn_readfirstlane(n_); } S.w = tw; S.pbase = pb4; S.A = (const char*)ZA; S.B = (const char*)(ws + W_WD); S.apanel = (size_t)256 * DFF * 2; S.astep = 0; S.bstep = (size_t)256 * DFF * 2;
      fill_rowstats(lds, ST2, pb4 * 256, tid);
      EpiRes2<true> E; E.H = RH; E.Yout = Y; E.sp = ST2; E.gp = g_mem; E.bp = b_mem; E.sn = ST3;
      if (SM_DOWN) gemm_phase(lds, DFF, DFF, DFF, S, E); }
    TEAM_BAR();
    { FRESH; wait_cnt(CNT + 16 * 7, 256u);
      ln_apply_rows(Y, ST3, p.in[24], p.in[25], TP + 2 * c, 2, tid); }
    { FRESH; ln_apply_rows(Y, ST3, p.in[24], p.in[25], pm * 256, 256, tid); }
}

extern "C" void kernel_launch(void* const* d_in, const int* in_sizes, int n_in, void* d_out, int out_size, void* d_ws, size_t ws_size, hipStream_t stream) {
    constexpr int LDS_BYTES = STAGE_BYTES + 20480;
    static int grid = 0;
    if (!grid) {
        int dev = 0, cus = 0, per_cu = 0;
        (void)hipGetDevice(&dev);
        (void)hipDeviceGetAttribute(&cus, hipDeviceAttributeMultiprocessorCount, dev);
        (void)hipFuncSetAttribute((const void*)fwd_megakernel, hipFuncAttributeMaxDynamicSharedMemorySize, LDS_BYTES);
        (void)hipOccupancyMaxActiveBlocksPerMultiprocessor(&per_cu, (const void*)fwd_megakernel, 512, LDS_BYTES);
        if (per_cu < 1) per_cu = 1;
        grid = cus * per_cu;
        if (ws_size < W_END) fprintf(stderr, "kernel_launch: workspace too small: %zu < %zu\n", ws_size, (size_t)W_END);
        fprintf(stderr, "kernel_launch: grid %d (cus %d x %d)%s\n", grid, cus, per_cu, grid == 256 ? "" : " -- this kernel needs exactly 256 workgroups");
    }
    Params p{};
    for (int i = 0; i < 26; ++i) p.in[i] = (const float*)d_in[i];
    p.out = (float*)d_out; p.ws = (unsigned char*)d_ws;
    unsigned char* ws = (unsigned char*)d_ws;
    int nj = 0, ts = 0;
    auto add = [&](const float* src, bf16_t* dst, int R, int C, int ldd, int mode, const float* rsc = nullptr) { Job& j = p.jobs[nj++]; j.src = src; j.dst = dst; j.rowscale = rsc; j.lds_ = C; j.ldd = ldd; j.tiles_c = C / 64; j.tile_start = ts; j.mode = mode; j.pad = 0; ts += (R / 64) * (C / 64); };
    add(p.in[6], (bf16_t*)(ws + W_WIN), 1024, 2560, 1024, 0);
    add(p.in[12], (bf16_t*)(ws + W_WOUT), 1024, 1024, 1024, 0);
    add(p.in[15], (bf16_t*)(ws + W_WQ), 1024, 1024, 1024, 0);
    add(p.in[16], (bf16_t*)(ws + W_WMKV), 1024, 1024, 1024, 0);
    add(p.in[17], (bf16_t*)(ws + W_WMKV) + (size_t)1024 * 1024, 1024, 1024, 1024, 0);
    add(p.in[18], (bf16_t*)(ws + W_WMO), 1024, 1024, 1024, 0);
    add(p.in[21], (bf16_t*)(ws + W_WGU), 1024, 2816, 1024, 1);
    add(p.in[22], (bf16_t*)(ws + W_WGU), 1024, 2816, 1024, 2);
    add(p.in[23], (bf16_t*)(ws + W_WD), 2816, 1024, 2816, 0);
    add(p.in[15], (bf16_t*)(ws + W_WQS), 1024, 1024, 1024, 0, p.in[13]);
    add(p.in[21], (bf16_t*)(ws + W_WGUS), 1024, 2816, 1024, 1, p.in[19]);
    add(p.in[22], (bf16_t*)(ws + W_WGUS), 1024, 2816, 1024, 2, p.in[19]);
    for (int b = 0; b < 16; ++b) add(p.in[3] + (size_t)b * 256 * 1024, (bf16_t*)(ws + W_VT) + (size_t)(8 + b) * 1024 * 256, 256, 1024, 256, 0);
    p.total_tiles = ts; p.pad = 0;
    void* args[] = {&p};
    hipError_t e = hipLaunchCooperativeKernel((const void*)fwd_megakernel, dim3(grid), dim3(512), args, LDS_BYTES, stream);
    if (e != hipSuccess) fprintf(stderr, "kernel_launch: cooperative launch failed: %s (grid %d)\n", hipGetErrorString(e), grid);
}
```

Before: 2.770 ms.

## Replace 4-block team split with per-block full-panel chains and private scratch

Each workgroup now owns one 256-row panel and computes every output column tile of each GEMM for it, instead of four workgroups sharing a panel's columns. The cross-block team barriers go away, and intermediates live in a compact per-panel scratch region that the block reuses and that is more likely to stay cache-resident. The small-GEMM sample path now splits K across all 8 waves of one block instead of two 4-wave groups. LDS shrinks, and the Z and SwiGLU stores use nontemporal hints. Each block now handles a longer serial chain of tiles with less parallel spread per panel, so load imbalance could grow.

```diff
diff --git a/kernel.hip b/kernel.hip
--- a/kernel.hip
+++ b/kernel.hip
@@ -17,13 +17,14 @@
 constexpr float QSCALE = 0.0625f * 1.4426950408889634f;
 
 constexpr size_t O_Y = 0, O_YS = 67108864, O_MK = 67633152, O_MV = 69730304, O_CP = 71827456, O_CS = 71835648, O_SV = 71852032;
-constexpr size_t W_XB = 0, W_ZA = (size_t)TT * 1024 * 2, W_R2 = W_ZA + (size_t)TP * DFF * 2, W_RH = W_R2 + (size_t)TP * 1024 * 2, W_SM = W_RH + (size_t)TP * 1024 * 2;
+constexpr size_t P_R1 = 0, P_R2 = 1441792, P_R3 = P_R2 + 524288, P_RH = P_R3 + 524288, PSZ = P_RH + 524288;
+constexpr size_t W_XB = 0, W_PR = (size_t)TT * 1024 * 2, W_SM = W_PR + 256 * PSZ;
 constexpr size_t S_Z = W_SM, S_R2 = S_Z + (size_t)TS * NZ * 2, S_R3 = S_R2 + (size_t)TS * 1024 * 2, S_H = S_R3 + (size_t)TS * 1024 * 2, S_ACT = S_H + (size_t)TS * 1024 * 2, W_W = S_ACT + (size_t)TS * DFF * 2;
 constexpr size_t W_WIN = W_W, W_WOUT = W_WIN + 5242880, W_WQ = W_WOUT + 2097152, W_WMO = W_WQ + 2097152, W_WMKV = W_WMO + 2097152,
                  W_WGU = W_WMKV + 4194304, W_WD = W_WGU + 11534336, W_MEMB = W_WD + 5767168, W_KB = W_MEMB + 4194304, W_VT = W_KB + 12582912,
                  W_WSB = W_VT + 12582912, W_ST = W_WSB + 131072  , W_CV = W_ST + 3 * (size_t)TT * 8  ,
                  W_WQS = W_CV + 2 * 1024 * 4 + 2 * 5632 * 4  , W_WGUS = W_WQS + 2097152, W_CNT = W_WGUS + 11534336  ,
-                 W_END = W_CNT + (16 + 256 + 64) * 64;
+                 W_END = W_CNT + (16 + 256) * 64;
 
 struct Job { const float* src; bf16_t* dst; const float* rowscale; int lds_, ldd, tiles_c, tile_start, mode, pad; };
 constexpr int NJOBS = 28;
@@ -80,10 +81,9 @@
     }
 };
 
-template <int N> struct OrderTeam {
-    static constexpr int n = N; int nrt, w, pbase; const char* A; const char* B; size_t apanel, astep, bstep;
-    __device__ __forceinline__ bool next(int i, Unit& u) const { if (i >= nrt) return false; const int L = i * 4 + w, pp = L / n, pn = L - pp * n; u.pm = pbase + pp; u.pn = pn; u.kind = 0;
-        u.a = A + (size_t)u.pm * apanel + (size_t)pn * astep; u.b = B + (size_t)pn * bstep; return true; }
+struct OrderChain {
+    int n, pm; const char* A; const char* B; size_t astep, bstep;
+    __device__ __forceinline__ bool next(int i, Unit& u) const { if (i >= n) return false; u.pm = pm; u.pn = i; u.kind = 0; u.a = A + (size_t)i * astep; u.b = B + (size_t)i * bstep; return true; }
 };
 struct OrderKV {
     int G, c; const char* A2; const char* B2;
@@ -191,7 +191,7 @@
 
 #define EPI_ARGS f32x4 (&acc)[2][2][4][2], const Unit& u, int wr, int wc, int fr, int fq, LAS unsigned char* lds, int pb
 #define EPI_NOPF __device__ __forceinline__ void prefetch(const Unit&, LAS unsigned char*, int, int) const {}
-constexpr int X_RMS = STAGE_BYTES, X_ROWS = STAGE_BYTES + 8192  , X_VEC = STAGE_BYTES + 16384  ;
+constexpr int X_RMS = STAGE_BYTES, X_ROWS = STAGE_BYTES + 8192  , X_VEC = STAGE_BYTES + 10240  ;
 #define EPI_LOOP_AM _Pragma("unroll") for (int ai = 0; ai < 2; ++ai) _Pragma("unroll") for (int m = 0; m < 4; ++m)
 
 __device__ __forceinline__ u32x4 pack8(const f32x4 a, const f32x4 b, const float s) {
@@ -215,7 +215,7 @@
         if (u.kind == 0) {
             EPI_LOOP_AM { bf16_t* rowp = Z + (size_t)(row0 + ai * HALF + m * 16) * NZ + col0;
 #pragma unroll
-                for (int bj = 0; bj < 2; ++bj) *(u32x4*)(rowp + bj * HALF) = pack8(acc[ai][bj][m][0], acc[ai][bj][m][1], 1.0f); }
+                for (int bj = 0; bj < 2; ++bj) __builtin_nontemporal_store(pack8(acc[ai][bj][m][0], acc[ai][bj][m][1], 1.0f), (u32x4*)(rowp + bj * HALF)); }
         } else if (u.pn < 4) {
             EPI_LOOP_AM { const size_t off = (size_t)(row0 + ai * HALF + m * 16) * 1024 + col0;
 #pragma unroll
@@ -271,7 +271,7 @@
         float mu[2][4], rstd[2][4]; u32x4 hw[4];
 #pragma unroll
         for (int m = 0; m < 4; ++m) hw[m] = *(const u32x4*)(H + (size_t)(row0 + m * 16) * 1024 + col0);
-        EPI_LOOP_AM { const f32x2 t_ = *(const LAS f32x2*)(lds + X_ROWS + ((u.pm & 3) * 256 + ai * HALF + wr * 64 + m * 16 + fr) * 8); mu[ai][m] = t_.x; rstd[ai][m] = t_.y; }
+        EPI_LOOP_AM { const f32x2 t_ = *(const LAS f32x2*)(lds + X_ROWS + (ai * HALF + wr * 64 + m * 16 + fr) * 8); mu[ai][m] = t_.x; rstd[ai][m] = t_.y; }
 #pragma unroll
         for (int bj = 0; bj < 2; ++bj) {
             const f32x4 gp0 = *(const f32x4*)(gp + col0 + bj * HALF), gp1 = *(const f32x4*)(gp + col0 + bj * HALF + 4), bp0 = *(const f32x4*)(bp + col0 + bj * HALF), bp1 = *(const f32x4*)(bp + col0 + bj * HALF + 4);
@@ -311,7 +311,7 @@
         for (int ai = 0; ai < 2; ++ai) {
 #pragma unroll
             for (int m = 0; m < 4; ++m) { const int row = row0 + ai * HALF + m * 16;
-                const f32x2 t_ = *(const LAS f32x2*)(lds + X_ROWS + ((u.pm & 3) * 256 + ai * HALF + wr * 64 + m * 16 + fr) * 8); const float m_ = t_.x, rs_ = t_.y;
+                const f32x2 t_ = *(const LAS f32x2*)(lds + X_ROWS + (ai * HALF + wr * 64 + m * 16 + fr) * 8); const float m_ = t_.x, rs_ = t_.y;
 #pragma unroll
                 for (int bj = 0; bj < 2; ++bj) { const f32x4 a = (acc[ai][bj][m][0] - Gv[bj][0] * m_) * rs_ + Bv[bj][0], b = (acc[ai][bj][m][1] - Gv[bj][1] * m_) * rs_ + Bv[bj][1];
                     *(u32x4*)(O + (size_t)row * 1024 + col0 + bj * HALF) = pack8(a, b, scale); } }
@@ -335,12 +335,12 @@
         for (int ai = 0; ai < 2; ++ai) {
 #pragma unroll
             for (int m = 0; m < 4; ++m) { const int row = row0 + ai * HALF + m * 16; f32x4 r[2];
-                const f32x2 t_ = *(const LAS f32x2*)(lds + X_ROWS + ((u.pm & 3) * 256 + ai * HALF + wr * 64 + m * 16 + fr) * 8); const float m_ = t_.x, rs_ = t_.y;
+                const f32x2 t_ = *(const LAS f32x2*)(lds + X_ROWS + (ai * HALF + wr * 64 + m * 16 + fr) * 8); const float m_ = t_.x, rs_ = t_.y;
 #pragma unroll
                 for (int n = 0; n < 2; ++n) { const f32x4 gv = (acc[ai][0][m][n] - Gg[n] * m_) * rs_ + Bg[n], uv = (acc[ai][1][m][n] - Gu[n] * m_) * rs_ + Bu[n];
 #pragma unroll
                     for (int j = 0; j < 4; ++j) r[n][j] = gv[j] * uv[j] * __builtin_amdgcn_rcpf(1.0f + __builtin_amdgcn_exp2f(-1.4426950408889634f * gv[j])); }
-                *(u32x4*)(act + (size_t)row * DFF + col0) = pack8(r[0], r[1], 1.0f); }
+                __builtin_nontemporal_store(pack8(r[0], r[1], 1.0f), (u32x4*)(act + (size_t)row * DFF + col0)); }
             asm volatile("" ::: "memory"); }
     }
 };
@@ -386,20 +386,18 @@
 __device__ __forceinline__ void small_gemm(LAS unsigned char* lds, const int nrt, const int ncg, const int K, const int lda, const int ldb, const AP aptr, const BP bptr, const F f) {
     int tid = threadIdx.x; asm volatile("" : "+v"(tid));
     const int lane = tid & 63, wid = __builtin_amdgcn_readfirstlane(tid >> 6), fr = lane & 15, fq = lane >> 4;
-    const int grp = wid >> 2, sub = wid & 3;
-    const int ntask = nrt * ncg, ksl = K >> 2;
+    const int ntask = nrt * ncg, ksl = K >> 3;
+    LAS f32x4* red = (LAS f32x4*)lds;
     constexpr int NACC = DUAL ? 8 : 4;
-    LAS f32x4* red = (LAS f32x4*)lds + grp * (3 * NACC * 64);
-    for (int t0 = blockIdx.x * 2; t0 < ntask; t0 += gridDim.x * 2) {
-        const bool act = t0 + grp < ntask; const int task = act ? t0 + grp : ntask - 1;
+    for (int task = blockIdx.x; task < ntask; task += gridDim.x) {
         const int rt = task % nrt, cg = task / nrt;
+        const bf16_t* ap = aptr(rt, cg) + (size_t)fr * lda + fq * 8 + wid * ksl;
+        const bf16_t* bp[4];
+#pragma unroll
+        for (int ct = 0; ct < 4; ++ct) bp[ct] = bptr(rt, cg, ct) + (size_t)fr * ldb + fq * 8 + wid * ksl;
         f32x4 acc[4], acc2[4];
 #pragma unroll
         for (int ct = 0; ct < 4; ++ct) { acc[ct] = (f32x4){0.f, 0.f, 0.f, 0.f}; acc2[ct] = (f32x4){0.f, 0.f, 0.f, 0.f}; }
-        const bf16_t* ap = aptr(rt, cg) + (size_t)fr * lda + fq * 8 + sub * ksl;
-        const bf16_t* bp[4];
-#pragma unroll
-        for (int ct = 0; ct < 4; ++ct) bp[ct] = bptr(rt, cg, ct) + (size_t)fr * ldb + fq * 8 + sub * ksl;
 #pragma unroll 2
         for (int k0 = 0; k0 < ksl; k0 += 32) {
             const bf16x8 a = *(const bf16x8*)(ap + k0);
@@ -407,14 +405,14 @@
             for (int ct = 0; ct < 4; ++ct) { const bf16x8 b = *(const bf16x8*)(bp[ct] + k0); acc[ct] = __builtin_amdgcn_mfma_f32_16x16x32_bf16(b, a, acc[ct], 0, 0, 0);
                 if (DUAL) { const bf16x8 b2 = *(const bf16x8*)(bp[ct] + (size_t)128 * ldb + k0); acc2[ct] = __builtin_amdgcn_mfma_f32_16x16x32_bf16(b2, a, acc2[ct], 0, 0, 0); } }
         }
-        if (sub != 0) {
-#pragma unroll
-            for (int ct = 0; ct < 4; ++ct) { red[((sub - 1) * NACC + ct) * 64 + lane] = acc[ct]; if (DUAL) red[((sub - 1) * NACC + 4 + ct) * 64 + lane] = acc2[ct]; }
+        if (wid != 0) {
+#pragma unroll
+            for (int ct = 0; ct < 4; ++ct) { red[((wid - 1) * NACC + ct) * 64 + lane] = acc[ct]; if (DUAL) red[((wid - 1) * NACC + 4 + ct) * 64 + lane] = acc2[ct]; }
         }
         __syncthreads();
-        if (act && sub == 0) {
-#pragma unroll
-            for (int w = 0; w < 3; ++w)
+        if (wid == 0) {
+#pragma unroll
+            for (int w = 0; w < 7; ++w)
 #pragma unroll
                 for (int ct = 0; ct < 4; ++ct) { acc[ct] += red[(w * NACC + ct) * 64 + lane]; if (DUAL) acc2[ct] += red[(w * NACC + 4 + ct) * 64 + lane]; }
 #pragma unroll
@@ -454,7 +452,7 @@
     int tid = threadIdx.x; asm volatile("" : "+v"(tid));
     const size_t t0 = (size_t)blockIdx.x * 512 + tid, nth = (size_t)gridDim.x * 512;
     unsigned char* ws = p.ws;
-    { unsigned* cn = (unsigned*)(ws + W_CNT); for (size_t i = t0; i < (16 + 256 + 64) * 16; i += nth) cn[i] = 0u; }
+    { unsigned* cn = (unsigned*)(ws + W_CNT); for (size_t i = t0; i < (16 + 256) * 16; i += nth) cn[i] = 0u; }
     { f32x4* st = (f32x4*)(ws + W_ST); for (size_t i = t0; i < (size_t)3 * TT * 2 / 4; i += nth) st[i] = (f32x4){0.f, 0.f, 0.f, 0.f}; }
     LAS bf16_t* tile = (LAS bf16_t*)lds;
     const int t = tid, r = t >> 3, cs = (t & 7) * 8;
@@ -687,15 +685,10 @@
 #define STAT_ADD(ST, row, h) do { unsafeAtomicAdd((ST) + (size_t)(row) * 2, (h[0] + h[1]) + (h[2] + h[3])); unsafeAtomicAdd((ST) + (size_t)(row) * 2 + 1, (h[0] * h[0] + h[1] * h[1]) + (h[2] * h[2] + h[3] * h[3])); } while (0)
 __device__ __forceinline__ void fill_rowstats(LAS unsigned char* lds, const float* st, const int row0, const int t) {
     typedef float f32x2 __attribute__((ext_vector_type(2)));
-#pragma unroll
-    for (int q = 0; q < 2; ++q) { float mu, rstd; row_mu_rstd(st, row0 + t + q * 512, mu, rstd); *(LAS f32x2*)(lds + X_ROWS + (t + q * 512) * 8) = (f32x2){mu, rstd}; }
+    if (t < 256) { float mu, rstd; row_mu_rstd(st, row0 + t, mu, rstd); *(LAS f32x2*)(lds + X_ROWS + t * 8) = (f32x2){mu, rstd}; }
     __syncthreads();
 }
-__device__ __forceinline__ unsigned char* opaque_uniform(unsigned char* q) {
-    unsigned lo = (unsigned)(unsigned long long)q, hi = (unsigned)((unsigned long long)q >> 32); asm volatile("" : "+v"(lo), "+v"(hi));
-    lo = __builtin_amdgcn_readfirstlane(lo); hi = __builtin_amdgcn_readfirstlane(hi); return (unsigned char*)(((unsigned long long)hi << 32) | lo);
-}
-#define FRESH unsigned char* ws = opaque_uniform(p.ws)
+#define FRESH unsigned char* ws = p.ws; asm volatile("" : "+s"(ws))
 #define Y (p.out)
 #define XB ((bf16_t*)(ws + W_XB))
 #define KB ((bf16_t*)(ws + W_KB))
@@ -719,10 +712,10 @@
 #define sH ((bf16_t*)(ws + S_H))
 #define sACT ((bf16_t*)(ws + S_ACT))
 #define SW_INIT SguW SW; SW.WSB = (const bf16_t*)(ws + W_WSB); SW.lng = p.in[7]; SW.lnb = p.in[8]; SW.b_s = p.in[10]; SW.w_conv = p.in[11]
-#define ZA ((bf16_t*)(ws + W_ZA))
-#define TB ((unsigned*)(ws + W_CNT) + (16 + 256) * 16)
-#define R2 ((bf16_t*)(ws + W_R2))
-#define RH ((bf16_t*)(ws + W_RH))
+#define R1 ((bf16_t*)(ws + W_PR + (size_t)pm * PSZ + P_R1))
+#define R2 ((bf16_t*)(ws + W_PR + (size_t)pm * PSZ + P_R2))
+#define R3 ((bf16_t*)(ws + W_PR + (size_t)pm * PSZ + P_R3))
+#define RH ((bf16_t*)(ws + W_PR + (size_t)pm * PSZ + P_RH))
 __global__ void __launch_bounds__(512, 2) fwd_megakernel(Params p) {
     extern __shared__ __attribute__((aligned(16))) unsigned char shm[];
     LAS unsigned char* lds = (LAS unsigned char*)shm;
@@ -741,63 +734,56 @@
       colvec((const bf16_t*)(ws + W_WGUS), (const bf16_t*)(ws + W_WGU), 5632, b_mem, GGU, BGU); }
     grid.sync();
 
-    const int tx = c & 7, tw = (c >> 3) & 3, T = tx * 8 + (c >> 5), pb4 = 4 * T, bb = T >> 3;
-    const int pm = pb4 + tw;
+    const int pm = (c & 7) * 32 + (c >> 3), bb = pm >> 5;
     int tid = threadIdx.x; asm volatile("" : "+v"(tid));
-    int tbk = 0;
-#define TEAM_BAR() do { FRESH; ++tbk; __syncthreads(); if (threadIdx.x == 0) { __builtin_amdgcn_fence(__ATOMIC_RELEASE, "agent"); unsigned* tb_ = TB + 16 * T; __hip_atomic_fetch_add(tb_, 1u, __ATOMIC_RELAXED, __HIP_MEMORY_SCOPE_AGENT); \
-        while (__hip_atomic_load(tb_, __ATOMIC_RELAXED, __HIP_MEMORY_SCOPE_AGENT) < 4u * (unsigned)tbk) __builtin_amdgcn_s_sleep(2); } __syncthreads(); __builtin_amdgcn_fence(__ATOMIC_ACQUIRE, "agent"); } while (0)
-    { FRESH; OrderTeam<10> S; { int n_ = 10; asm volatile("" : "+v"(n_)); S.nrt = __builtin_amdgcn_readfirstlane(n_); } S.w = tw; S.pbase = pb4; S.A = (const char*)XB; S.B = (const char*)(ws + W_WIN); S.apanel = 256 * 1024 * 2; S.astep = 0; S.bstep = 256 * 1024 * 2;
-      EpiZ E; E.Z = ZA; E.outk = nullptr; E.outv = nullptr; E.kb = nullptr; E.vt = nullptr;
+    const size_t vrow = (size_t)pm * 256;
+    { FRESH; OrderChain S; S.n = 10; S.pm = pm; S.A = (const char*)(XB + vrow * 1024); S.B = (const char*)(ws + W_WIN); S.astep = 0; S.bstep = 256 * 1024 * 2;
+      EpiZ E; E.Z = R1 - vrow * NZ; E.outk = nullptr; E.outv = nullptr; E.kb = nullptr; E.vt = nullptr;
       if (SM_Z) gemm_phase(lds, 1024, 1024, 1024, S, E); }
-    TEAM_BAR();
-    if (threadIdx.x == 0) { FRESH; __hip_atomic_store(ZF + 16 * pm, 1u, __ATOMIC_RELAXED, __HIP_MEMORY_SCOPE_AGENT); }
+    __syncthreads();
+    if (threadIdx.x == 0) { FRESH; __builtin_amdgcn_fence(__ATOMIC_RELEASE, "agent"); __hip_atomic_store(ZF + 16 * pm, 1u, __ATOMIC_RELAXED, __HIP_MEMORY_SCOPE_AGENT); }
     if (c < 64) { FRESH; SW_INIT; const int sb = c >> 2, sh = c & 3;
         sgu_tile(lds, tid, SW, sZ + (size_t)sb * 32 * NZ, nullptr, p.in[4] + (size_t)sb * 1024, sR2 + (size_t)sb * 32 * 1024, sh, 32, p.out + O_SV + (size_t)sb * 32 * 512, p.out + O_CS + (size_t)sb * 1024);
         signal_cnt(CNT + 16 * 0); }
     { FRESH; SW_INIT; const bool halo = (pm & 31) != 0;
-      if (halo && tw == 0) wait_cnt(ZF + 16 * (pm - 1), 1u);
-      const bf16_t* Zp = ZA + (size_t)pm * 256 * NZ; bf16_t* Mp = R2 + (size_t)pm * 256 * 1024;
+      if (halo) wait_cnt(ZF + 16 * (pm - 1), 1u);
+      const bf16_t* prevz = (const bf16_t*)(ws + W_PR + (size_t)(pm - 1) * PSZ + P_R1) + (size_t)254 * NZ;
       for (int tl = 0; tl < 8; ++tl) { const int blk = tl >> 2, h = tl & 3;
-          const bf16_t* Zt = Zp + (size_t)blk * 128 * NZ;
-          sgu_tile(lds, tid, SW, Zt, (blk || halo) ? Zt - 2 * NZ : nullptr, nullptr, Mp + (size_t)blk * 128 * 1024, h, 128, nullptr, (blk == 1 && (pm & 31) == 31) ? p.out + O_CP + (size_t)bb * 1024 : nullptr); } }
-    TEAM_BAR();
+          const bf16_t* Zt = R1 + (size_t)blk * 128 * NZ;
+          sgu_tile(lds, tid, SW, Zt, blk ? Zt - 2 * NZ : (halo ? prevz : nullptr), nullptr, R2 + (size_t)blk * 128 * 1024, h, 128, nullptr, (blk == 1 && (pm & 31) == 31) ? p.out + O_CP + (size_t)bb * 1024 : nullptr); } }
     { FRESH; wait_cnt(CNT + 16 * 0, 64u);
       const bf16_t* Bt = (const bf16_t*)(ws + W_WOUT); const float* xs = p.in[1];
       small_gemm<false>(lds, 32, 16, 1024, 1024, 1024, SG_A(sR2, 1024), SG_B(Bt, 1024),
           [=](int r, int col, const f32x4 v, const f32x4) { const size_t off = (size_t)r * 1024 + col; const f32x4 hh = *(const f32x4*)(xs + off) * ALPHA + v;
               u32x2 w; w.x = cvt_pk_bf16(hh[0], hh[1]); w.y = cvt_pk_bf16(hh[2], hh[3]); *(u32x2*)(sH + off) = w; const f32x4 h = (f32x4){bflo(w.x), bfhi(w.x), bflo(w.y), bfhi(w.y)}; STAT_ADD(ST1, TP + r, h); });
       signal_cnt(CNT + 16 * 1); }
-    { FRESH; OrderTeam<4> S; { int n_ = 4; asm volatile("" : "+v"(n_)); S.nrt = __builtin_amdgcn_readfirstlane(n_); } S.w = tw; S.pbase = pb4; S.A = (const char*)R2; S.B = (const char*)(ws + W_WOUT); S.apanel = 256 * 1024 * 2; S.astep = 0; S.bstep = 256 * 1024 * 2;
-      EpiRes1 E; E.base = p.in[0]; E.H = RH; E.st = ST1;
+    { FRESH; OrderChain S; S.n = 4; S.pm = pm; S.A = (const char*)R2; S.B = (const char*)(ws + W_WOUT); S.astep = 0; S.bstep = 256 * 1024 * 2;
+      EpiRes1 E; E.base = p.in[0]; E.H = RH - vrow * 1024; E.st = ST1;
       if (SM_WOUT) gemm_phase(lds, 1024, 1024, 1024, S, E); }
-    TEAM_BAR();
     { FRESH; wait_cnt(CNT + 16 * 1, 256u);
       const bf16_t* Bt = (const bf16_t*)(ws + W_WQS);
       small_gemm<false>(lds, 32, 16, 1024, 1024, 1024, SG_A(sH, 1024), SG_B(Bt, 1024),
           [=](int r, int col, const f32x4 v, const f32x4) { float mu, rstd; row_mu_rstd(ST1, TP + r, mu, rstd); const f32x4 q = ((v - *(const f32x4*)(GQ + col) * mu) * rstd + *(const f32x4*)(BQ + col)) * QSCALE;
               u32x2 w; w.x = cvt_pk_bf16(q[0], q[1]); w.y = cvt_pk_bf16(q[2], q[3]); *(u32x2*)(sR2 + (size_t)r * 1024 + col) = w; });
       signal_cnt(CNT + 16 * 2); }
-    { FRESH; OrderTeam<4> S; { int n_ = 4; asm volatile("" : "+v"(n_)); S.nrt = __builtin_amdgcn_readfirstlane(n_); } S.w = tw; S.pbase = pb4; S.A = (const char*)RH; S.B = (const char*)(ws + W_WQS); S.apanel = 256 * 1024 * 2; S.astep = 0; S.bstep = 256 * 1024 * 2;
-      fill_rowstats(lds, ST1, pb4 * 256, tid);
-      EpiFoldBf16 E; E.O = R2; E.G = GQ; E.Bc = BQ; E.scale = QSCALE;
+    { FRESH; OrderChain S; S.n = 4; S.pm = pm; S.A = (const char*)RH; S.B = (const char*)(ws + W_WQS); S.astep = 0; S.bstep = 256 * 1024 * 2;
+      fill_rowstats(lds, ST1, pm * 256, tid);
+      EpiFoldBf16 E; E.O = R2 - vrow * 1024; E.G = GQ; E.Bc = BQ; E.scale = QSCALE;
       if (SM_WQ) gemm_phase(lds, 1024, 1024, 1024, S, E); }
     { FRESH; wait_cnt(CNT + 16 * 2, 256u);
       if (c < 128) { sample_scores(sR2, KB, sR3, lds); signal_cnt(CNT + 16 * 3); } }
-    { FRESH; OrderTeam<4> S; { int n_ = 4; asm volatile("" : "+v"(n_)); S.nrt = __builtin_amdgcn_readfirstlane(n_); } S.w = tw; S.pbase = pb4; S.A = (const char*)R2; S.B = (const char*)(KB + (size_t)bb * 256 * 1024); S.apanel = 256 * 1024 * 2; S.astep = 512; S.bstep = 512;
-      EpiSoftmax E; E.P = XB;
-      int K_ = 256; asm volatile("" : "+v"(K_)); K_ = __builtin_amdgcn_readfirstlane(K_);
-      if (SM_S) gemm_phase(lds, K_, 1024, 1024, S, E); }
+    { FRESH; OrderChain S; S.n = 4; S.pm = pm; S.A = (const char*)R2; S.B = (const char*)(KB + (size_t)bb * 256 * 1024); S.astep = 512; S.bstep = 512;
+      EpiSoftmax E; E.P = R3 - vrow * 1024;
+      if (SM_S) gemm_phase(lds, 256, 1024, 1024, S, E); }
     { FRESH; wait_cnt(CNT + 16 * 3, 128u);
       const bf16_t* vt = VT;
       small_gemm<false>(lds, 32, 16, 256, 1024, 256, [=](int rt, int cg_) { return sR3 + (size_t)(rt * 16) * 1024 + (cg_ >> 2) * 256; },
           [=](int rt, int cg_, int ct) { return vt + ((size_t)(8 + (rt >> 1)) * 1024 + cg_ * 64 + ct * 16) * 256; },
           [=](int r, int col, const f32x4 v, const f32x4) { u32x2 w; w.x = cvt_pk_bf16(v[0], v[1]); w.y = cvt_pk_bf16(v[2], v[3]); *(u32x2*)(sR2 + (size_t)r * 1024 + col) = w; });
       signal_cnt(CNT + 16 * 4); }
-    { FRESH; OrderTeam<4> S; { int n_ = 4; asm volatile("" : "+v"(n_)); S.nrt = __builtin_amdgcn_readfirstlane(n_); } S.w = tw; S.pbase = pb4; S.A = (const char*)XB; S.B = (const char*)(VT + (size_t)bb * 1024 * 256); S.apanel = 256 * 1024 * 2; S.astep = 512; S.bstep = (size_t)256 * 256 * 2;
-      EpiBf16 E; E.O = R2; E.ldc = 1024; E.scale = 1.0f;
+    { FRESH; OrderChain S; S.n = 4; S.pm = pm; S.A = (const char*)R3; S.B = (const char*)(VT + (size_t)bb * 1024 * 256); S.astep = 512; S.bstep = (size_t)256 * 256 * 2;
+      EpiBf16 E; E.O = R2 - vrow * 1024; E.ldc = 1024; E.scale = 1.0f;
       if (SM_PV) gemm_phase(lds, 256, 1024, 256, S, E); }
-    TEAM_BAR();
     { FRESH; wait_cnt(CNT + 16 * 4, 256u);
       const bf16_t* Bt = (const bf16_t*)(ws + W_WMO);
       small_gemm<false>(lds, 32, 16, 1024, 1024, 1024, SG_A(sR2, 1024), SG_B(Bt, 1024),
@@ -806,11 +792,10 @@
               const f32x4 hh = ((h1 - mu) * rstd * *(const f32x4*)(g_mix + col) + *(const f32x4*)(b_mix + col)) * ALPHA + v;
               u32x2 w; w.x = cvt_pk_bf16(hh[0], hh[1]); w.y = cvt_pk_bf16(hh[2], hh[3]); *(u32x2*)(sH + off) = w; const f32x4 h = (f32x4){bflo(w.x), bfhi(w.x), bflo(w.y), bfhi(w.y)}; STAT_ADD(ST2, TP + r, h); });
       signal_cnt(CNT + 16 * 5); }
-    { FRESH; OrderTeam<4> S; { int n_ = 4; asm volatile("" : "+v"(n_)); S.nrt = __builtin_amdgcn_readfirstlane(n_); } S.w = tw; S.pbase = pb4; S.A = (const char*)R2; S.B = (const char*)(ws + W_WMO); S.apanel = 256 * 1024 * 2; S.astep = 0; S.bstep = 256 * 1024 * 2;
-      fill_rowstats(lds, ST1, pb4 * 256, tid);
-      EpiRes2<false> E; E.H = RH; E.Yout = nullptr; E.sp = ST1; E.gp = g_mix; E.bp = b_mix; E.sn = ST2;
+    { FRESH; OrderChain S; S.n = 4; S.pm = pm; S.A = (const char*)R2; S.B = (const char*)(ws + W_WMO); S.astep = 0; S.bstep = 256 * 1024 * 2;
+      fill_rowstats(lds, ST1, pm * 256, tid);
+      EpiRes2<false> E; E.H = RH - vrow * 1024; E.Yout = nullptr; E.sp = ST1; E.gp = g_mix; E.bp = b_mix; E.sn = ST2;
       if (SM_WMO) gemm_phase(lds, 1024, 1024, 1024, S, E); }
-    TEAM_BAR();
     { FRESH; wait_cnt(CNT + 16 * 5, 256u);
       const bf16_t* Bt = (const bf16_t*)(ws + W_WGUS);
       small_gemm<true>(lds, 32, 44, 1024, 1024, 1024, SG_A(sH, 1024),
@@ -821,11 +806,10 @@
               for (int j = 0; j < 4; ++j) o[j] = g[j] * uu[j] * __builtin_amdgcn_rcpf(1.0f + __builtin_amdgcn_exp2f(-1.4426950408889634f * g[j]));
               u32x2 w; w.x = cvt_pk_bf16(o[0], o[1]); w.y = cvt_pk_bf16(o[2], o[3]); *(u32x2*)(sACT + (size_t)r * DFF + col) = w; });
       signal_cnt(CNT + 16 * 6); }
-    { FRESH; OrderTeam<22> S; { int n_ = 22; asm volatile("" : "+v"(n_)); S.nrt = __builtin_amdgcn_readfirstlane(n_); } S.w = tw; S.pbase = pb4; S.A = (const char*)RH; S.B = (const char*)(ws + W_WGUS); S.apanel = 256 * 1024 * 2; S.astep = 0; S.bstep = 256 * 1024 * 2;
-      fill_rowstats(lds, ST2, pb4 * 256, tid);
-      EpiSwiglu E; E.act = ZA; E.G = GGU; E.Bc = BGU;
+    { FRESH; OrderChain S; S.n = 22; S.pm = pm; S.A = (const char*)RH; S.B = (const char*)(ws + W_WGUS); S.astep = 0; S.bstep = 256 * 1024 * 2;
+      fill_rowstats(lds, ST2, pm * 256, tid);
+      EpiSwiglu E; E.act = R1 - vrow * DFF; E.G = GGU; E.Bc = BGU;
       if (SM_GU) gemm_phase(lds, 1024, 1024, 1024, S, E); }
-    TEAM_BAR();
     { FRESH; wait_cnt(CNT + 16 * 6, 256u);
       const bf16_t* Bt = (const bf16_t*)(ws + W_WD);
       small_gemm<false>(lds, 32, 16, DFF, DFF, DFF, SG_A(sACT, DFF), SG_B(Bt, DFF),
@@ -833,18 +817,18 @@
               const u32x2 hw = *(const u32x2*)(sH + off); const f32x4 h2 = (f32x4){bflo(hw.x), bfhi(hw.x), bflo(hw.y), bfhi(hw.y)};
               const f32x4 h = ((h2 - mu) * rstd * *(const f32x4*)(g_mem + col) + *(const f32x4*)(b_mem + col)) * ALPHA + v; *(f32x4*)(Y + (size_t)TP * 1024 + off) = h; STAT_ADD(ST3, TP + r, h); });
       signal_cnt(CNT + 16 * 7); }
-    { FRESH; OrderTeam<4> S; { int n_ = 4; asm volatile("" : "+v"(n_)); S.nrt = __builtin_amdgcn_readfirstlane(n_); } S.w = tw; S.pbase = pb4; S.A = (const char*)ZA; S.B = (const char*)(ws + W_WD); S.apanel = (size_t)256 * DFF * 2; S.astep = 0; S.bstep = (size_t)256 * DFF * 2;
-      fill_rowstats(lds, ST2, pb4 * 256, tid);
-      EpiRes2<true> E; E.H = RH; E.Yout = Y; E.sp = ST2; E.gp = g_mem; E.bp = b_mem; E.sn = ST3;
+    { FRESH; OrderChain S; S.n = 4; S.pm = pm; S.A = (const char*)R1; S.B = (const char*)(ws + W_WD); S.astep = 0; S.bstep = (size_t)256 * DFF * 2;
+      fill_rowstats(lds, ST2, pm * 256, tid);
+      EpiRes2<true> E; E.H = RH - vrow * 1024; E.Yout = Y; E.sp = ST2; E.gp = g_mem; E.bp = b_mem; E.sn = ST3;
       if (SM_DOWN) gemm_phase(lds, DFF, DFF, DFF, S, E); }
-    TEAM_BAR();
     { FRESH; wait_cnt(CNT + 16 * 7, 256u);
       ln_apply_rows(Y, ST3, p.in[24], p.in[25], TP + 2 * c, 2, tid); }
+    __syncthreads();
     { FRESH; ln_apply_rows(Y, ST3, p.in[24], p.in[25], pm * 256, 256, tid); }
 }
 
 extern "C" void kernel_launch(void* const* d_in, const int* in_sizes, int n_in, void* d_out, int out_size, void* d_ws, size_t ws_size, hipStream_t stream) {
-    constexpr int LDS_BYTES = STAGE_BYTES + 20480;
+    constexpr int LDS_BYTES = STAGE_BYTES + 16384;
     static int grid = 0;
     if (!grid) {
         int dev = 0, cus = 0, per_cu = 0;
```

After: 2.747 ms. Within noise of the previous version (-0.8%).
